# Kernel optimization log

Hardware: AMD Instinct MI355X
Metric: run time of the kernel (lower is better)

The kernel has to match this reference:

```python
"""Hybrid bidirectional encoder layer (Hymba-style parallel head groups).

One trunk layer = macaron SwiGLU half-step -> parallel token mixing (banded
windowed GQA with sink logits + bidirectional chunkwise retention) through one
combined input projection and one output projection -> macaron SwiGLU
half-step; then a final RMSNorm. The same parameter arrays are applied to two
request groups:
  x_prompt (BATCH, SEQ, D_MODEL)         -> y_prompt (BATCH, SEQ, D_MODEL)
  x_sample (DEC_BATCH, DEC_SEQ, D_MODEL) -> y_sample (DEC_BATCH, DEC_SEQ, D_MODEL)
"""
import jax, jax.numpy as jnp
from jax import lax

D_MODEL = 1024
BATCH = 4
SEQ = 8192
DEPTH = 1
DEC_BATCH = 8
DEC_SEQ = 2048

MIX_WIDTH = D_MODEL
ATTN_WIDTH = MIX_WIDTH // 2
RET_WIDTH = MIX_WIDTH - ATTN_WIDTH
ATTN_HEAD_DIM = 64
N_ATTN_HEADS = ATTN_WIDTH // ATTN_HEAD_DIM
N_KV_HEADS = 2
GQA_GROUP = N_ATTN_HEADS // N_KV_HEADS
WINDOW = 128
ATTN_BLOCK = 128
ROT_DIM = ATTN_HEAD_DIM // 4
ROPE_THETA = 500000.0
RET_HEAD_DIM = 128
N_RET_HEADS = RET_WIDTH // RET_HEAD_DIM
RET_CHUNK = 128
RET_ROT_THETA = 10000.0
D_FF = 2816
EPS = 1e-6
NEG_BIG = -1e30
D_IN = (N_ATTN_HEADS * ATTN_HEAD_DIM + 2 * N_KV_HEADS * ATTN_HEAD_DIM
        + 4 * RET_WIDTH)


def _rmsnorm(x, g):
    xf = x.astype(jnp.float32)
    y = xf * lax.rsqrt(jnp.mean(xf * xf, axis=-1, keepdims=True) + EPS)
    return (y * g.astype(jnp.float32)).astype(x.dtype)


def _swiglu(x, w_gate, w_up, w_down):
    return (jax.nn.silu(x @ w_gate) * (x @ w_up)) @ w_down


def _rotate(x, cos, sin):
    half = x.shape[-1] // 2
    x1, x2 = x[..., :half], x[..., half:]
    return jnp.concatenate([x1 * cos - x2 * sin, x2 * cos + x1 * sin], axis=-1)


def _banded_sink_attention(q, k, v, sink):
    """q (B,S,Hq,d), k/v (B,S,Hkv,d), sink (Hq,). Each query attends to keys with
    |i-j| <= WINDOW plus a per-head sink logit in the softmax denominator."""
    B, S = q.shape[0], q.shape[1]
    C = ATTN_BLOCK
    NB = S // C
    d = ATTN_HEAD_DIM
    qb = q.reshape(B, NB, C, N_KV_HEADS, GQA_GROUP, d) * (d ** -0.5)
    pad = ((0, 0), (C, C), (0, 0), (0, 0))
    kp = jnp.pad(k, pad).reshape(B, NB + 2, C, N_KV_HEADS, d)
    vp = jnp.pad(v, pad).reshape(B, NB + 2, C, N_KV_HEADS, d)
    kw = jnp.concatenate([kp[:, :-2], kp[:, 1:-1], kp[:, 2:]], axis=2)
    vw = jnp.concatenate([vp[:, :-2], vp[:, 1:-1], vp[:, 2:]], axis=2)
    scores = jnp.einsum('bnqhgd,bnkhd->bnhgqk', qb, kw,
                        preferred_element_type=jnp.float32)
    qpos = jnp.arange(NB)[:, None] * C + jnp.arange(C)[None, :]
    kpos = jnp.arange(NB)[:, None] * C - C + jnp.arange(3 * C)[None, :]
    rel = kpos[:, None, :] - qpos[:, :, None]
    valid = (jnp.abs(rel) <= WINDOW) & (kpos >= 0)[:, None, :] & (kpos < S)[:, None, :]
    scores = jnp.where(valid[None, :, None, None], scores, NEG_BIG)
    sink_l = sink.astype(jnp.float32).reshape(N_KV_HEADS, GQA_GROUP)[None, None, :, :, None, None]
    m = jnp.maximum(jnp.max(scores, axis=-1, keepdims=True), sink_l)
    p = jnp.exp(scores - m)
    p = p / (jnp.sum(p, axis=-1, keepdims=True) + jnp.exp(sink_l - m))
    out = jnp.einsum('bnhgqk,bnkhd->bnqhgd', p.astype(v.dtype), vw)
    return out.reshape(B, S, N_ATTN_HEADS * d)


def _retention_one_direction(q, k, v, log_decay):
    """Chunkwise-recurrent retention, one direction (j <= i).
    q,k (B,H,S,dk), v (B,H,S,dv), log_decay (H,) negative. Returns float32 (B,H,S,dv)."""
    B, H, S, dk = q.shape
    dv = v.shape[-1]
    C = RET_CHUNK
    NC = S // C
    ld = log_decay.astype(jnp.float32)
    qc = q.astype(jnp.float32).reshape(B, H, NC, C, dk)
    kc = k.astype(jnp.float32).reshape(B, H, NC, C, dk)
    vc = v.astype(jnp.float32).reshape(B, H, NC, C, dv)
    idx = jnp.arange(C, dtype=jnp.float32)
    diff = idx[:, None] - idx[None, :]
    D = jnp.where(diff >= 0, jnp.exp(ld[:, None, None] * jnp.maximum(diff, 0.0)), 0.0)
    inner = jnp.einsum('bhnid,bhnjd->bhnij', qc, kc) * D[None, :, None]
    o_inner = jnp.einsum('bhnij,bhnje->bhnie', inner, vc)
    k_to_end = kc * jnp.exp(ld[:, None] * (C - 1.0 - idx))[None, :, None, :, None]
    kv_chunk = jnp.einsum('bhnjd,bhnje->nbhde', k_to_end, vc)
    chunk_decay = jnp.exp(ld * C)[None, :, None, None]

    def step(state, kv_n):
        return state * chunk_decay + kv_n, state

    _, states_prev = lax.scan(step, jnp.zeros((B, H, dk, dv), jnp.float32), kv_chunk)
    q_from_start = qc * jnp.exp(ld[:, None] * (idx + 1.0))[None, :, None, :, None]
    o_cross = jnp.einsum('bhnid,nbhde->bhnie', q_from_start, states_prev)
    return (o_inner + o_cross).reshape(B, H, S, dv)


def _layer(x, ffn1_norm, ffn1_w_gate, ffn1_w_up, ffn1_w_down, mix_norm, w_in,
           attn_sink, attn_out_norm, ret_log_decay_fwd, ret_log_decay_bwd, w_out,
           ffn2_norm, ffn2_w_gate, ffn2_w_up, ffn2_w_down):
    B, S, _ = x.shape
    h = x + 0.5 * _swiglu(_rmsnorm(x, ffn1_norm), ffn1_w_gate, ffn1_w_up, ffn1_w_down)

    u = _rmsnorm(h, mix_norm)
    proj = u @ w_in
    o1 = N_ATTN_HEADS * ATTN_HEAD_DIM
    o2 = o1 + N_KV_HEADS * ATTN_HEAD_DIM
    o3 = o2 + N_KV_HEADS * ATTN_HEAD_DIM
    o4 = o3 + RET_WIDTH
    o5 = o4 + RET_WIDTH
    o6 = o5 + RET_WIDTH
    aq, ak, av, rq, rk, rv, rg = jnp.split(proj, [o1, o2, o3, o4, o5, o6], axis=-1)

    pos = jnp.arange(S, dtype=jnp.float32)

    inv_a = ROPE_THETA ** (-jnp.arange(0, ROT_DIM, 2, dtype=jnp.float32) / ROT_DIM)
    ang_a = pos[:, None] * inv_a[None, :]
    cos_a = jnp.cos(ang_a)[None, :, None, :].astype(x.dtype)
    sin_a = jnp.sin(ang_a)[None, :, None, :].astype(x.dtype)
    aq = aq.reshape(B, S, N_ATTN_HEADS, ATTN_HEAD_DIM)
    ak = ak.reshape(B, S, N_KV_HEADS, ATTN_HEAD_DIM)
    av = av.reshape(B, S, N_KV_HEADS, ATTN_HEAD_DIM)
    aq = jnp.concatenate([_rotate(aq[..., :ROT_DIM], cos_a, sin_a), aq[..., ROT_DIM:]], axis=-1)
    ak = jnp.concatenate([_rotate(ak[..., :ROT_DIM], cos_a, sin_a), ak[..., ROT_DIM:]], axis=-1)
    attn_out = _rmsnorm(_banded_sink_attention(aq, ak, av, attn_sink), attn_out_norm)

    inv_r = RET_ROT_THETA ** (-jnp.linspace(0.0, 1.0, RET_HEAD_DIM // 2, dtype=jnp.float32))
    ang_r = pos[:, None] * inv_r[None, :]
    cos_r = jnp.cos(ang_r)[None, None].astype(x.dtype)
    sin_r = jnp.sin(ang_r)[None, None].astype(x.dtype)
    rq = rq.reshape(B, S, N_RET_HEADS, RET_HEAD_DIM).transpose(0, 2, 1, 3)
    rk = rk.reshape(B, S, N_RET_HEADS, RET_HEAD_DIM).transpose(0, 2, 1, 3)
    rv = rv.reshape(B, S, N_RET_HEADS, RET_HEAD_DIM).transpose(0, 2, 1, 3)
    rq = _rotate(rq, cos_r, sin_r)
    rk = _rotate(rk, cos_r, sin_r) * (RET_HEAD_DIM ** -0.5)
    ret_f = _retention_one_direction(rq, rk, rv, ret_log_decay_fwd)
    ret_b = jnp.flip(_retention_one_direction(jnp.flip(rq, 2), jnp.flip(rk, 2), jnp.flip(rv, 2),
                                              ret_log_decay_bwd), 2)
    ret = ret_f + ret_b
    mu = jnp.mean(ret, axis=-1, keepdims=True)
    var = jnp.mean(jnp.square(ret - mu), axis=-1, keepdims=True)
    ret = ((ret - mu) * lax.rsqrt(var + EPS)).astype(x.dtype)
    ret = ret.transpose(0, 2, 1, 3).reshape(B, S, RET_WIDTH)
    ret_out = jax.nn.silu(rg) * ret

    h = h + jnp.concatenate([attn_out, ret_out], axis=-1) @ w_out

    h = h + 0.5 * _swiglu(_rmsnorm(h, ffn2_norm), ffn2_w_gate, ffn2_w_up, ffn2_w_down)
    return h


def _trunk(x, ffn1_norm, ffn1_w_gate, ffn1_w_up, ffn1_w_down, mix_norm, w_in,
           attn_sink, attn_out_norm, ret_log_decay_fwd, ret_log_decay_bwd, w_out,
           ffn2_norm, ffn2_w_gate, ffn2_w_up, ffn2_w_down, final_norm):
    h = x
    for l in range(DEPTH):
        h = _layer(h, ffn1_norm[l], ffn1_w_gate[l], ffn1_w_up[l], ffn1_w_down[l],
                   mix_norm[l], w_in[l], attn_sink[l], attn_out_norm[l],
                   ret_log_decay_fwd[l], ret_log_decay_bwd[l], w_out[l],
                   ffn2_norm[l], ffn2_w_gate[l], ffn2_w_up[l], ffn2_w_down[l])
    return _rmsnorm(h, final_norm)


def setup_inputs(seed: int = 0) -> dict:
    key = jax.random.key(seed)
    ks = jax.random.split(key, 20)
    f32 = jnp.float32

    def w(k, shape, fan_in):
        return jax.random.normal(k, shape, f32) * (fan_in ** -0.5)

    def gain(k, shape):
        return 1.0 + 0.05 * jax.random.normal(k, shape, f32)

    base_decay = jnp.log1p(-jnp.exp2(-5.0 - jnp.arange(N_RET_HEADS, dtype=f32)))
    return {
        "x_prompt": jax.random.normal(ks[0], (BATCH, SEQ, D_MODEL), f32),
        "x_sample": jax.random.normal(ks[1], (DEC_BATCH, DEC_SEQ, D_MODEL), f32),
        "ffn1_norm": gain(ks[2], (DEPTH, D_MODEL)),
        "ffn1_w_gate": w(ks[3], (DEPTH, D_MODEL, D_FF), D_MODEL),
        "ffn1_w_up": w(ks[4], (DEPTH, D_MODEL, D_FF), D_MODEL),
        "ffn1_w_down": w(ks[5], (DEPTH, D_FF, D_MODEL), D_FF),
        "mix_norm": gain(ks[6], (DEPTH, D_MODEL)),
        "w_in": w(ks[7], (DEPTH, D_MODEL, D_IN), D_MODEL),
        "attn_sink": 0.5 * jax.random.normal(ks[8], (DEPTH, N_ATTN_HEADS), f32),
        "attn_out_norm": gain(ks[9], (DEPTH, ATTN_WIDTH)),
        "ret_log_decay_fwd": base_decay[None, :] * (1.0 + 0.05 * jax.random.normal(ks[10], (DEPTH, N_RET_HEADS), f32)),
        "ret_log_decay_bwd": base_decay[None, :] * (1.0 + 0.05 * jax.random.normal(ks[11], (DEPTH, N_RET_HEADS), f32)),
        "w_out": w(ks[12], (DEPTH, MIX_WIDTH, D_MODEL), MIX_WIDTH),
        "ffn2_norm": gain(ks[13], (DEPTH, D_MODEL)),
        "ffn2_w_gate": w(ks[14], (DEPTH, D_MODEL, D_FF), D_MODEL),
        "ffn2_w_up": w(ks[15], (DEPTH, D_MODEL, D_FF), D_MODEL),
        "ffn2_w_down": w(ks[16], (DEPTH, D_FF, D_MODEL), D_FF),
        "final_norm": gain(ks[17], (D_MODEL,)),
    }


def reference(x_prompt, x_sample, ffn1_norm, ffn1_w_gate, ffn1_w_up, ffn1_w_down,
              mix_norm, w_in, attn_sink, attn_out_norm, ret_log_decay_fwd,
              ret_log_decay_bwd, w_out, ffn2_norm, ffn2_w_gate, ffn2_w_up,
              ffn2_w_down, final_norm):
    y_prompt = _trunk(x_prompt, ffn1_norm, ffn1_w_gate, ffn1_w_up, ffn1_w_down, mix_norm,
                      w_in, attn_sink, attn_out_norm, ret_log_decay_fwd, ret_log_decay_bwd,
                      w_out, ffn2_norm, ffn2_w_gate, ffn2_w_up, ffn2_w_down, final_norm)
    y_sample = _trunk(x_sample, ffn1_norm, ffn1_w_gate, ffn1_w_up, ffn1_w_down, mix_norm,
                      w_in, attn_sink, attn_out_norm, ret_log_decay_fwd, ret_log_decay_bwd,
                      w_out, ffn2_norm, ffn2_w_gate, ffn2_w_up, ffn2_w_down, final_norm)
    return (y_prompt, y_sample)
```

## Files before the change

kernel.hip:

```cpp
#include <hip/hip_runtime.h>
#include <hip/hip_cooperative_groups.h>
#include <cstdio>
#include <cstdint>
namespace cg = cooperative_groups;
#ifndef MK_ONE_LAUNCH
#define MK_ONE_LAUNCH 0
#endif
namespace pg8 {
#define PG8_LAS __attribute__((address_space(3)))
typedef unsigned short bf16_t;
typedef short bf16x8 __attribute__((ext_vector_type(8)));
typedef float f32x4 __attribute__((ext_vector_type(4)));
typedef unsigned u32x4 __attribute__((ext_vector_type(4)));
constexpr int BM = 256, BK = 64, HALF = 128, HTB = HALF * BK * 2  , STAGE_BYTES = 8 * HTB, NXCD = 8, WGM = 8;

__host__ __device__ __forceinline__ int lds_byte(int r, int c) { const int st = (r >> 4) * 2 + (c >> 5), rr = r & 15, cc = c & 31, ob = rr * 64 + cc * 2; return st * 1024 + (ob ^ (((ob >> 9) & 1) << 5)); }
__host__ __device__ __forceinline__ void stage_rc(int b, int& R, int& C) { const int st = b / 1024, sb = b % 1024, swz = sb ^ (((sb >> 9) & 1) << 5); R = (st >> 1) * 16 + swz / 64; C = (st & 1) * 32 + (swz % 64) / 2; }
__host__ __device__ __forceinline__ int perm32(int rho) { const int n = rho >> 4, i = rho & 15; return 8 * (i >> 2) + 4 * n + (i & 3); }

struct Unit { int pm, pn; };
struct Gemm { const bf16_t* A; const bf16_t* Bt; int M, N, K; };

struct StaticOrder {
    int nM, nN, nwg, G, c;
    __host__ __device__ void init(int M, int N, int G_, int c_) { nM = M / BM; nN = N / BM; nwg = nM * nN; G = G_; c = c_; }
    __host__ __device__ bool next(int i, Unit& u) const {
        const long L = (long)i * G + c; if (L >= nwg) return false;
        int wgid = (int)L; { const int q = nwg / NXCD, r = nwg % NXCD, xcd = wgid % NXCD, off = wgid / NXCD; wgid = (xcd < r ? xcd * (q + 1) : r * (q + 1) + (xcd - r) * q) + off; }
        const int nig = WGM * nN, gid = wgid / nig, fm = gid * WGM, gsz = (nM - fm) < WGM ? (nM - fm) : WGM;
        u.pm = fm + ((wgid % nig) % gsz); u.pn = (wgid % nig) / gsz; return true;
    }
    __device__ __forceinline__ void a_ready(const Unit&) const {}
    __device__ __forceinline__ void done(const Unit&) const {}
};

__device__ __forceinline__ unsigned cvt_pk_bf16(float lo, float hi) { unsigned r; asm volatile("v_cvt_pk_bf16_f32 %0, %1, %2" : "=v"(r) : "v"(lo), "v"(hi)); return r; }
typedef float f32x2 __attribute__((ext_vector_type(2)));
template <class Epi, class Sched, bool ALIGN_EPI = false, bool SP2 = false>
__device__ __forceinline__ void gemm_phase(PG8_LAS unsigned char* lds, const Gemm g, const Sched& S, const Epi& E) {
    const int tid = threadIdx.x, wid = __builtin_amdgcn_readfirstlane(tid >> 6), lane = tid & 63, wr = wid >> 2, wc = wid & 3, fr = lane & 15, fq = lane >> 4;
    const int K = g.K, nt = K / BK;
    unsigned voffA[2], voffB[2];
#pragma unroll
    for (int i = 0; i < 2; ++i) { int R, C; stage_rc(tid * 16 + i * 8192, R, C); const int Rb = Epi::PERM ? ((R & ~31) + perm32(R & 31)) : R;
        voffA[i] = (unsigned)(R * K + C) * 2u; voffB[i] = (unsigned)(Rb * K + C) * 2u; }
    const size_t kstep = (size_t)(BK * 2);
    const size_t hstep = (size_t)HALF * K * 2;
    const size_t tstep = 2 * hstep;
    const unsigned ldsw = (unsigned)wid * 1024u;
    const int aoff = lds_byte(wr * 64 + fr, fq * 8), boff = lds_byte(wc * 32 + fr, fq * 8);
#define PG8_SA(b, h) (((b) * 2 + (h)) * HTB)
#define PG8_SB(b, h) ((4 + (b) * 2 + (h)) * HTB)
#define PG8_STAGE(bufoff, gbase, voff) do { _Pragma("unroll") for (int _i = 0; _i < 2; ++_i) \
        __builtin_amdgcn_global_load_lds((const unsigned*)((const char*)(gbase) + (voff)[_i]), (PG8_LAS unsigned*)(lds + (bufoff) + ldsw + _i * 8192), 16, 0, 0); } while (0)
#define PG8_LDA(dst, b, h) do { _Pragma("unroll") for (int m = 0; m < 4; ++m) _Pragma("unroll") for (int k = 0; k < 2; ++k) dst[m][k] = *(const PG8_LAS bf16x8*)(lds + PG8_SA(b, h) + aoff + m * 2048 + k * 1024); } while (0)
#define PG8_LDB(dst, b, h) do { _Pragma("unroll") for (int n = 0; n < 2; ++n) _Pragma("unroll") for (int k = 0; k < 2; ++k) dst[n][k] = *(const PG8_LAS bf16x8*)(lds + PG8_SB(b, h) + boff + n * 2048 + k * 1024); } while (0)
#define PG8_MMA(ai, bj, At, Bt) do { __builtin_amdgcn_s_setprio(1); _Pragma("unroll") for (int m = 0; m < 4; ++m) _Pragma("unroll") for (int n = 0; n < 2; ++n) _Pragma("unroll") for (int k = 0; k < 2; ++k) \
        acc[ai][bj][m][n] = __builtin_amdgcn_mfma_f32_16x16x32_bf16(Bt[n][k], At[m][k], acc[ai][bj][m][n], 0, 0, 0); __builtin_amdgcn_s_setprio(0); } while (0)
#define PG8_WAIT_V(n) asm volatile("s_waitcnt vmcnt(" #n ")" ::: "memory")
#define PG8_WAIT_L(n) asm volatile("s_waitcnt lgkmcnt(" #n ")" ::: "memory")
#define PG8_BAR __builtin_amdgcn_s_barrier()
#define PG8_SCHED __builtin_amdgcn_sched_barrier(0)
    Unit cur, nxt; int ui = 0;
    if (!S.next(0, cur)) return;
    f32x4 acc[2][2][4][2];
#pragma unroll
    for (int a = 0; a < 2; ++a)
#pragma unroll
        for (int b = 0; b < 2; ++b)
#pragma unroll
            for (int m = 0; m < 4; ++m)
#pragma unroll
                for (int n = 0; n < 2; ++n) acc[a][b][m][n] = (f32x4){0.f, 0.f, 0.f, 0.f};
    bf16x8 At[4][2], B0[2][2], B1[2][2];
    const char* cA = (const char*)g.A + (size_t)cur.pm * tstep; const char* cB = (const char*)g.Bt + (size_t)cur.pn * tstep;
    S.a_ready(cur);
    if constexpr (SP2) {
        PG8_STAGE(PG8_SB(0, 0), cB, voffB); PG8_STAGE(PG8_SB(0, 1), cB + hstep, voffB); PG8_STAGE(PG8_SA(0, 0), cA, voffA); PG8_STAGE(PG8_SA(0, 1), cA + hstep, voffA);
        if (wr == 1) PG8_BAR;
        PG8_WAIT_V(2); PG8_BAR;
        PG8_STAGE(PG8_SB(1, 0), cB + kstep, voffB); PG8_STAGE(PG8_SA(1, 0), cA + kstep, voffA); PG8_STAGE(PG8_SB(1, 1), cB + hstep + kstep, voffB);
        PG8_WAIT_V(6); PG8_BAR;
    } else {
        PG8_STAGE(PG8_SB(0, 0), cB, voffB); PG8_STAGE(PG8_SA(0, 0), cA, voffA); PG8_STAGE(PG8_SB(0, 1), cB + hstep, voffB); PG8_STAGE(PG8_SA(0, 1), cA + hstep, voffA);
        if (wr == 1) PG8_BAR;
        PG8_WAIT_V(4); PG8_BAR;
        PG8_STAGE(PG8_SB(1, 0), cB + kstep, voffB); PG8_STAGE(PG8_SA(1, 0), cA + kstep, voffA); PG8_STAGE(PG8_SB(1, 1), cB + hstep + kstep, voffB);
        PG8_WAIT_V(6); PG8_BAR;
    }
    for (;;) {
        const bool has_next = S.next(ui + 1, nxt);
        const char* nA = has_next ? (const char*)g.A + (size_t)nxt.pm * tstep : cA; const char* nB = has_next ? (const char*)g.Bt + (size_t)nxt.pn * tstep : cB;
        for (int t = 0; t < nt; t += 2) {
            const bool last = (t == nt - 2);
            const char* a1 = cA + (size_t)(t + 1) * kstep;
            const char* a2 = last ? nA : cA + (size_t)(t + 2) * kstep; const char* b2 = last ? nB : cB + (size_t)(t + 2) * kstep;
            const char* a3 = a2 + kstep; const char* b3 = b2 + kstep;
            if (last && has_next) S.a_ready(nxt);
            if constexpr (SP2) {
            PG8_LDB(B0, 0, 0); PG8_LDB(B1, 0, 1); PG8_SCHED; PG8_LDA(At, 0, 0); PG8_STAGE(PG8_SA(1, 1), a1 + hstep, voffA);
            PG8_WAIT_V(8); PG8_WAIT_L(0); PG8_BAR; PG8_MMA(0, 0, At, B0); PG8_MMA(0, 1, At, B1); PG8_BAR; PG8_SCHED;
            PG8_LDA(At, 0, 1); PG8_STAGE(PG8_SB(0, 0), b2, voffB); PG8_STAGE(PG8_SB(0, 1), b2 + hstep, voffB); PG8_STAGE(PG8_SA(0, 0), a2, voffA);
            PG8_WAIT_V(8); PG8_WAIT_L(0); PG8_BAR; PG8_MMA(1, 0, At, B0); PG8_MMA(1, 1, At, B1); PG8_BAR; PG8_SCHED;
            PG8_LDB(B0, 1, 0); PG8_LDB(B1, 1, 1); PG8_SCHED; PG8_LDA(At, 1, 0); PG8_STAGE(PG8_SA(0, 1), a2 + hstep, voffA);
            PG8_WAIT_V(8); PG8_WAIT_L(0); PG8_BAR; PG8_MMA(0, 0, At, B0); PG8_MMA(0, 1, At, B1); PG8_BAR; PG8_SCHED;
            PG8_LDA(At, 1, 1); PG8_STAGE(PG8_SB(1, 0), b3, voffB); PG8_STAGE(PG8_SB(1, 1), b3 + hstep, voffB); PG8_STAGE(PG8_SA(1, 0), a3, voffA);
            PG8_WAIT_V(8); PG8_WAIT_L(0); PG8_BAR; PG8_MMA(1, 0, At, B0); PG8_MMA(1, 1, At, B1); PG8_BAR; PG8_SCHED;
            } else {
            PG8_LDB(B0, 0, 0); PG8_SCHED; PG8_LDA(At, 0, 0); PG8_STAGE(PG8_SA(1, 1), a1 + hstep, voffA);
            PG8_WAIT_L(8); PG8_BAR; PG8_WAIT_L(0); PG8_MMA(0, 0, At, B0); PG8_BAR; PG8_SCHED;
            PG8_LDB(B1, 0, 1); PG8_STAGE(PG8_SB(0, 0), b2, voffB);
            PG8_BAR; PG8_WAIT_L(0); PG8_MMA(0, 1, At, B1); PG8_BAR;
            PG8_LDA(At, 0, 1); PG8_STAGE(PG8_SA(0, 0), a2, voffA);
            PG8_BAR; PG8_WAIT_L(0); PG8_MMA(1, 0, At, B0); PG8_BAR; PG8_SCHED;
            PG8_STAGE(PG8_SB(0, 1), b2 + hstep, voffB);
            PG8_WAIT_V(6); PG8_BAR; PG8_MMA(1, 1, At, B1); PG8_BAR;
            PG8_LDB(B0, 1, 0); PG8_SCHED; PG8_LDA(At, 1, 0); PG8_STAGE(PG8_SA(0, 1), a2 + hstep, voffA);
            PG8_WAIT_L(8); PG8_BAR; PG8_WAIT_L(0); PG8_MMA(0, 0, At, B0); PG8_BAR; PG8_SCHED;
            PG8_LDB(B1, 1, 1); PG8_STAGE(PG8_SB(1, 0), b3, voffB);
            PG8_BAR; PG8_WAIT_L(0); PG8_MMA(0, 1, At, B1); PG8_BAR;
            PG8_LDA(At, 1, 1); PG8_STAGE(PG8_SA(1, 0), a3, voffA);
            PG8_BAR; PG8_WAIT_L(0); PG8_MMA(1, 0, At, B0); PG8_BAR; PG8_SCHED;
            PG8_STAGE(PG8_SB(1, 1), b3 + hstep, voffB);
            PG8_WAIT_V(6); PG8_BAR; PG8_MMA(1, 1, At, B1); PG8_BAR;
            }
        }
        if constexpr (ALIGN_EPI) { if (wr == 0) PG8_BAR; }
        if constexpr (!Epi::AFTER_DRAIN) { E(acc, cur, wr, wc, fr, fq); S.done(cur); }
        if (!has_next) break;
#pragma unroll
        for (int a = 0; a < 2; ++a)
#pragma unroll
            for (int b = 0; b < 2; ++b)
#pragma unroll
                for (int m = 0; m < 4; ++m)
#pragma unroll
                    for (int n = 0; n < 2; ++n) acc[a][b][m][n] = (f32x4){0.f, 0.f, 0.f, 0.f};
        cur = nxt; cA = nA; cB = nB; ++ui;
        if constexpr (ALIGN_EPI) { if (wr == 1) PG8_BAR; }
    }
    PG8_WAIT_V(0);
    if constexpr (!ALIGN_EPI) { if (wr == 0) PG8_BAR; }
    PG8_BAR;
    if constexpr (Epi::AFTER_DRAIN) { E.fused(acc, cur, wr, wc, fr, fq, lds, wid, lane); S.done(cur); }
#undef PG8_SA
#undef PG8_SB
#undef PG8_STAGE
#undef PG8_LDA
#undef PG8_LDB
#undef PG8_MMA
#undef PG8_WAIT_V
#undef PG8_WAIT_L
#undef PG8_BAR
#undef PG8_SCHED
}
}

#ifndef PG8_SP2
#define PG8_SP2 true
#endif
#ifndef PG8_ALIGN
#define PG8_ALIGN true
#endif

#define LAS __attribute__((address_space(3)))
using pg8::bf16_t; using pg8::bf16x8; using pg8::f32x4; using pg8::u32x4;
typedef float f32x2_t __attribute__((ext_vector_type(2)));
typedef __bf16 bf16x2_t __attribute__((ext_vector_type(2)));
__device__ __forceinline__ unsigned cvt_pk_bf16(float lo, float hi) { f32x2_t v = {lo, hi}; bf16x2_t b = __builtin_convertvector(v, bf16x2_t); return __builtin_bit_cast(unsigned, b); }
typedef unsigned u32x2 __attribute__((ext_vector_type(2)));
constexpr int T = 49152, TP = 32768, D = 1024, FF = 2816, DIN = 2816, NTHR = 512;
constexpr float EPS = 1e-6f;
constexpr size_t MiB = 1u << 20;
constexpr size_t WU = (size_t)2816 * 1024 * 2;
constexpr size_t WS_WGU1 = 0, WS_WD1 = 2 * WU, WS_WIN = 3 * WU, WS_WOUT = 4 * WU, WS_WGU2 = WS_WOUT + 2 * MiB, WS_WD2 = WS_WGU2 + 2 * WU;
constexpr size_t WS_TABR = WS_WD2 + WU, WS_TABA = WS_TABR + 8192 * 64 * 8, WS_SSQ = WS_TABA + 8192 * 8 * 8;
constexpr size_t WS_ACTA = 48 * MiB, WS_ACTB = 144 * MiB, WS_HID = 240 * MiB, WS_END = 504 * MiB;
static_assert(WS_SSQ + (size_t)T * 16 * 4 <= WS_ACTA, "ws map");
static_assert(WS_ACTA + (size_t)T * D * 2 <= WS_ACTB && WS_ACTB + (size_t)T * D * 2 <= WS_HID && WS_HID + (size_t)T * FF * 2 <= WS_END, "ws map");
constexpr int LDS_BYTES = 147456;

struct Params { const float* in[18]; float* out; unsigned char* ws; int ph_lo, ph_hi; };

__device__ __forceinline__ float silu_f(float x) { return x * __builtin_amdgcn_rcpf(1.0f + __builtin_amdgcn_exp2f(-1.4426950408889634f * x)); }
__device__ __forceinline__ float fexp(float x) { return __builtin_amdgcn_exp2f(1.4426950408889634f * x); }
__device__ __forceinline__ float bf2f(unsigned short b) { return __builtin_bit_cast(float, ((unsigned)b) << 16); }
__device__ __forceinline__ unsigned f2bf(float f) { unsigned u = __builtin_bit_cast(unsigned, f); return (u + 0x7fffu + ((u >> 16) & 1u)) >> 16; }
__device__ __forceinline__ unsigned pk2(float lo, float hi) { return f2bf(lo) | (f2bf(hi) << 16); }
__device__ __forceinline__ float wave_sum(float v) {
#pragma unroll
    for (int o = 1; o < 64; o <<= 1) v += __shfl_xor(v, o);
    return v;
}
__device__ __forceinline__ int row_pos(int row) { return row < TP ? (row & 8191) : (row & 2047); }
__device__ __forceinline__ float row_rstd(const float* ssq, int row, int fq) {
    const f32x4 p = *(const f32x4*)(ssq + (size_t)row * 16 + 4 * fq);
    float s = (p[0] + p[1]) + (p[2] + p[3]);
    s += __shfl_xor(s, 16); s += __shfl_xor(s, 32);
    return __builtin_amdgcn_rsqf(s * (1.0f / 1024.0f) + EPS);
}

template <bool SCALE> struct EpiSwiGLU {
    static constexpr bool PERM = true, AFTER_DRAIN = false;
    bf16_t* O; const float* ssq;
    __device__ __forceinline__ void operator()(const f32x4 (&acc)[2][2][4][2], const pg8::Unit& u, int wr, int wc, int fr, int fq) const {
        const int row0 = u.pm * 256 + wr * 64 + fr, col0 = u.pn * 128 + wc * 32 + 8 * fq;
#pragma unroll
        for (int ai = 0; ai < 2; ++ai)
#pragma unroll
            for (int m = 0; m < 4; ++m) {
                const int row = row0 + ai * 128 + m * 16;
                float r = 1.f; if (SCALE) r = row_rstd(ssq, row, fq);
                const f32x4 g0 = acc[ai][0][m][0] * r, g1 = acc[ai][0][m][1] * r, u0 = acc[ai][1][m][0] * r, u1 = acc[ai][1][m][1] * r;
                u32x4 w;
                w.x = cvt_pk_bf16(silu_f(g0[0]) * u0[0], silu_f(g0[1]) * u0[1]); w.y = cvt_pk_bf16(silu_f(g0[2]) * u0[2], silu_f(g0[3]) * u0[3]);
                w.z = cvt_pk_bf16(silu_f(g1[0]) * u1[0], silu_f(g1[1]) * u1[1]); w.w = cvt_pk_bf16(silu_f(g1[2]) * u1[2], silu_f(g1[3]) * u1[3]);
                *(u32x4*)(O + (size_t)row * FF + col0) = w;
            }
    }
};
template <bool WB, bool WS> struct EpiResid {
    static constexpr bool PERM = true, AFTER_DRAIN = false;
    const float* res0; const float* res1; float* out; bf16_t* outb; float* ssq; float scale;
    __device__ __forceinline__ void operator()(const f32x4 (&acc)[2][2][4][2], const pg8::Unit& u, int wr, int wc, int fr, int fq) const {
        const int row0 = u.pm * 256 + wr * 64 + fr, col0 = u.pn * 256 + wc * 32 + 8 * fq;
        const float* rb = (u.pm * 256 < TP) ? res0 : res1;
#pragma unroll
        for (int ai = 0; ai < 2; ++ai)
#pragma unroll
            for (int m = 0; m < 4; ++m) {
                const int row = row0 + ai * 128 + m * 16; float ss = 0.f;
#pragma unroll
                for (int bj = 0; bj < 2; ++bj) {
                    const size_t off = (size_t)row * D + col0 + bj * 128;
                    const f32x4 x0 = *(const f32x4*)(rb + off), x1 = *(const f32x4*)(rb + off + 4);
                    const f32x4 v0 = x0 + acc[ai][bj][m][0] * scale, v1 = x1 + acc[ai][bj][m][1] * scale;
                    *(f32x4*)(out + off) = v0; *(f32x4*)(out + off + 4) = v1;
                    if (WB) { u32x4 w; w.x = cvt_pk_bf16(v0[0], v0[1]); w.y = cvt_pk_bf16(v0[2], v0[3]); w.z = cvt_pk_bf16(v1[0], v1[1]); w.w = cvt_pk_bf16(v1[2], v1[3]); *(u32x4*)(outb + off) = w; }
                    if (WS) ss += ((v0[0] * v0[0] + v0[1] * v0[1]) + (v0[2] * v0[2] + v0[3] * v0[3])) + ((v1[0] * v1[0] + v1[1] * v1[1]) + (v1[2] * v1[2] + v1[3] * v1[3]));
                }
                if (WS) { ss += __shfl_xor(ss, 16); ss += __shfl_xor(ss, 32); if (fq == 0) ssq[(size_t)row * 16 + u.pn * 4 + wc] = ss; }
            }
    }
};
struct EpiProj {
    static constexpr bool PERM = true, AFTER_DRAIN = false;
    bf16_t* O; const float* ssq; const float* tabA; const float* tabR;
    __device__ __forceinline__ void operator()(const f32x4 (&acc)[2][2][4][2], const pg8::Unit& u, int wr, int wc, int fr, int fq) const {
        const int row0 = u.pm * 256 + wr * 64 + fr, col0 = u.pn * 256 + wc * 32 + 8 * fq;
#pragma unroll
        for (int ai = 0; ai < 2; ++ai)
#pragma unroll
            for (int m = 0; m < 4; ++m) {
                const int row = row0 + ai * 128 + m * 16; const int pos = row_pos(row);
                const float r = row_rstd(ssq, row, fq);
#pragma unroll
                for (int bj = 0; bj < 2; ++bj) {
                    const int seg = 2 * u.pn + bj;
                    float sc = r; if (seg < 4) sc = r * 0.125f; if (seg >= 10 && seg < 14) sc = r * 0.08838834764831845f;
                    f32x4 v0 = acc[ai][bj][m][0] * sc, v1 = acc[ai][bj][m][1] * sc;
                    const bool rotA = (seg <= 4) && ((wc & 1) == 0) && (fq < 2), rotR = (seg >= 6 && seg < 14);
                    if (rotA || rotR) {
                        const float* tp = rotA ? (tabA + ((size_t)pos * 8 + 4 * fq) * 2) : (tabR + ((size_t)pos * 64 + 16 * wc + 4 * fq) * 2);
                        const f32x4 t0 = *(const f32x4*)tp, t1 = *(const f32x4*)(tp + 4);
                        const float c[4] = {t0[0], t0[2], t1[0], t1[2]}, s[4] = {t0[1], t0[3], t1[1], t1[3]};
#pragma unroll
                        for (int j = 0; j < 4; ++j) { const float x1 = v0[j], x2 = v1[j]; v0[j] = x1 * c[j] - x2 * s[j]; v1[j] = x2 * c[j] + x1 * s[j]; }
                    }
                    u32x4 w; w.x = cvt_pk_bf16(v0[0], v0[1]); w.y = cvt_pk_bf16(v0[2], v0[3]); w.z = cvt_pk_bf16(v1[0], v1[1]); w.w = cvt_pk_bf16(v1[2], v1[3]);
                    *(u32x4*)(O + (size_t)row * DIN + col0 + bj * 128) = w;
                }
            }
    }
};

__device__ __forceinline__ void p0_item(const float* W, int ldw, int sc, const float* gain, int gain_lim, bf16_t* WT, int K, int n0, int k0, LAS float* scr, int lane) {
#pragma unroll 8
    for (int i = 0; i < 32; ++i) { const int kk = 2 * i + (lane >> 5), k = k0 + kk; float v = W[(size_t)k * ldw + sc]; if (gain && k < gain_lim) v *= gain[k]; scr[kk * 33 + (lane & 31)] = v; }
    asm volatile("s_waitcnt lgkmcnt(0)" ::: "memory");
    const int c = lane & 7;
#pragma unroll
    for (int j = 0; j < 4; ++j) { const int n = (lane >> 3) + 8 * j; const LAS float* s = scr + (8 * c) * 33 + n;
        u32x4 o; o.x = pk2(s[0 * 33], s[1 * 33]); o.y = pk2(s[2 * 33], s[3 * 33]); o.z = pk2(s[4 * 33], s[5 * 33]); o.w = pk2(s[6 * 33], s[7 * 33]);
        *(u32x4*)(WT + (size_t)(n0 + n) * K + k0 + 8 * c) = o; }
    asm volatile("s_waitcnt lgkmcnt(0)" ::: "memory");
}
__device__ __forceinline__ int win_srccol(int n) {
    if (n < 640) { const int p = n & 63; if (p < 16) return (n - p) + ((p & 3) | ((p & 4) << 1) | ((p & 8) >> 1)); return n; }
    if (n >= 768 && n < 1792) { const int p = (n - 768) & 127, q = p >> 3, nn = (p >> 2) & 1, j = p & 3; return (n - p) + nn * 64 + 4 * q + j; }
    return n;
}
__device__ __forceinline__ void p0_prologue(const Params& p, LAS unsigned char* lds, int G) {
    const int tid = threadIdx.x, lane = tid & 63, wave = tid >> 6;
    LAS float* scr = (LAS float*)(lds + wave * 16384);
    const int gw = blockIdx.x * 8 + wave, NGW = G * 8;
    constexpr int I_GU = 16 * 176, I_D = 44 * 32, I_IN = 16 * 88, I_OUT = 16 * 32;
    constexpr int NITEMS = 2 * I_GU + 2 * I_D + I_IN + I_OUT;
    for (int it = gw; it < NITEMS; it += NGW) {
        int r = it;
        if (r < 2 * I_GU) {
            const int which = r / I_GU; r -= which * I_GU; const int nb = r % 176, kb = r / 176, n0 = nb * 32;
            const int pn = n0 >> 8, q = n0 & 255, bj = q >> 7, hid = pn * 128 + (q & 127) + (lane & 31);
            const float* W = which == 0 ? (bj ? p.in[4] : p.in[3]) : (bj ? p.in[15] : p.in[14]);
            p0_item(W, FF, hid, which == 0 ? nullptr : p.in[13], 1 << 30, (bf16_t*)(p.ws + (which == 0 ? WS_WGU1 : WS_WGU2)), D, n0, kb * 64, scr, lane); continue; }
        r -= 2 * I_GU;
        if (r < 2 * I_D) {
            const int which = r / I_D; r -= which * I_D; const int nb = r % 32, kb = r / 32, n0 = nb * 32;
            p0_item(which == 0 ? p.in[5] : p.in[16], D, n0 + (lane & 31), nullptr, 0, (bf16_t*)(p.ws + (which == 0 ? WS_WD1 : WS_WD2)), FF, n0, kb * 64, scr, lane); continue; }
        r -= 2 * I_D;
        if (r < I_IN) { const int nb = r % 88, kb = r / 88, n0 = nb * 32;
            p0_item(p.in[7], DIN, win_srccol(n0 + (lane & 31)), p.in[6], 1 << 30, (bf16_t*)(p.ws + WS_WIN), D, n0, kb * 64, scr, lane); continue; }
        r -= I_IN;
        { const int nb = r % 32, kb = r / 32, n0 = nb * 32;
            p0_item(p.in[12], D, n0 + (lane & 31), p.in[9], 512, (bf16_t*)(p.ws + WS_WOUT), D, n0, kb * 64, scr, lane); }
    }
    bf16_t* XN = (bf16_t*)(p.ws + WS_ACTA);
    const f32x4* gp = (const f32x4*)p.in[2] + lane;
    for (int row = gw; row < T; row += NGW) {
        const float* xrow = row < TP ? p.in[0] + (size_t)row * D : p.in[1] + (size_t)(row - TP) * D;
        const f32x4* xr = (const f32x4*)xrow + lane; f32x4 v[4]; float s = 0.f;
#pragma unroll
        for (int j = 0; j < 4; ++j) { v[j] = xr[64 * j]; s += (v[j][0] * v[j][0] + v[j][1] * v[j][1]) + (v[j][2] * v[j][2] + v[j][3] * v[j][3]); }
        const float rstd = __builtin_amdgcn_rsqf(wave_sum(s) * (1.f / D) + EPS);
        u32x2* o8 = (u32x2*)(XN + (size_t)row * D) + lane;
#pragma unroll
        for (int j = 0; j < 4; ++j) { const f32x4 g = gp[64 * j]; u32x2 w; w.x = pk2(v[j][0] * rstd * g[0], v[j][1] * rstd * g[1]); w.y = pk2(v[j][2] * rstd * g[2], v[j][3] * rstd * g[3]); o8[64 * j] = w; }
    }
    float* tabR = (float*)(p.ws + WS_TABR); float* tabA = (float*)(p.ws + WS_TABA);
    for (int idx = blockIdx.x * NTHR + tid; idx < 8192 * 72; idx += G * NTHR) {
        const int pos = idx / 72, f = idx - pos * 72;
        const float inv = f < 64 ? exp2f(-13.287712379549449f * ((float)f * (1.0f / 63.0f))) : exp2f(-18.931568569324174f * ((float)(2 * (f - 64)) * (1.0f / 16.0f)));
        double rev = (double)pos * (double)inv * 0.15915494309189535; rev -= __builtin_rint(rev);
        const float frv = (float)rev, c = __builtin_amdgcn_cosf(frv), s = __builtin_amdgcn_sinf(frv);
        float* o = f < 64 ? tabR + ((size_t)pos * 64 + f) * 2 : tabA + ((size_t)pos * 8 + (f - 64)) * 2;
        o[0] = c; o[1] = s;
    }
}

#define MMA16(b, a, c) __builtin_amdgcn_mfma_f32_16x16x32_bf16((b), (a), (c), 0, 0, 0)
#define LDS16(ptr) (*(const LAS bf16x8*)(ptr))

__device__ __forceinline__ void attn_phase(const Params& p, LAS unsigned char* lds, int G) {
    const int tid = threadIdx.x, lane = tid & 63, wave = tid >> 6, fr = lane & 15, fq = lane >> 4;
    const bf16_t* proj = (const bf16_t*)(p.ws + WS_HID); bf16_t* mix = (bf16_t*)(p.ws + WS_ACTB);
    LAS bf16_t* Kl = (LAS bf16_t*)lds;
    LAS bf16_t* Vt = (LAS bf16_t*)(lds + 18432);
    LAS bf16_t* Pl = (LAS bf16_t*)(lds + 36864 + wave * 9216);
    LAS float* stat = (LAS float*)(lds + 110592);
    const int h = wave, kvh = h >> 2;
    const float sink = p.in[8][h];
    for (int unit = blockIdx.x; unit < T / 64; unit += G) {
        const int row0 = unit * 64;
        int sstart, send; if (row0 < TP) { sstart = row0 & ~8191; send = sstart + 8192; } else { sstart = TP + ((row0 - TP) & ~2047); send = sstart + 2048; }
        bf16x8 qf[4][2];
#pragma unroll
        for (int m = 0; m < 4; ++m)
#pragma unroll
            for (int k = 0; k < 2; ++k) qf[m][k] = *(const bf16x8*)(proj + (size_t)(row0 + 16 * m + fr) * DIN + h * 64 + 32 * k + 8 * fq);
        f32x4 o[4][4]; float mrow[4], lrow[4];
#pragma unroll
        for (int m = 0; m < 4; ++m) { mrow[m] = sink; lrow[m] = 1.f;
#pragma unroll
            for (int n = 0; n < 4; ++n) o[m][n] = (f32x4){0.f, 0.f, 0.f, 0.f}; }
        for (int kb = 0; kb < 5; ++kb) {
            const int kstart = row0 - 128 + 64 * kb;
            if (kstart < sstart || kstart >= send) continue;
            __syncthreads();
#pragma unroll
            for (int i = 0; i < 2; ++i) {
                const int id = tid + NTHR * i, kv = id >> 9, key = (id >> 3) & 63, dch = id & 7;
                const bf16_t* src = proj + (size_t)(kstart + key) * DIN + 512 + kv * 64 + dch * 8;
                const u32x4 kq = *(const u32x4*)src, vq = *(const u32x4*)(src + 128);
                *(LAS u32x4*)(Kl + (kv * 64 + key) * 72 + dch * 8) = kq;
                LAS bf16_t* vd = Vt + (kv * 64 + dch * 8) * 72 + key;
                vd[0 * 72] = (bf16_t)(vq.x & 0xffffu); vd[1 * 72] = (bf16_t)(vq.x >> 16); vd[2 * 72] = (bf16_t)(vq.y & 0xffffu); vd[3 * 72] = (bf16_t)(vq.y >> 16);
                vd[4 * 72] = (bf16_t)(vq.z & 0xffffu); vd[5 * 72] = (bf16_t)(vq.z >> 16); vd[6 * 72] = (bf16_t)(vq.w & 0xffffu); vd[7 * 72] = (bf16_t)(vq.w >> 16);
            }
            __syncthreads();
            f32x4 s[4][4];
#pragma unroll
            for (int n = 0; n < 4; ++n) {
                const bf16x8 b0 = LDS16(Kl + (kvh * 64 + 16 * n + fr) * 72 + 8 * fq), b1 = LDS16(Kl + (kvh * 64 + 16 * n + fr) * 72 + 32 + 8 * fq);
#pragma unroll
                for (int m = 0; m < 4; ++m) { f32x4 a = (f32x4){0.f, 0.f, 0.f, 0.f}; a = MMA16(b0, qf[m][0], a); a = MMA16(b1, qf[m][1], a); s[m][n] = a; }
            }
#pragma unroll
            for (int m = 0; m < 4; ++m) {
                const int i = row0 + 16 * m + fr; float mx = mrow[m];
#pragma unroll
                for (int n = 0; n < 4; ++n)
#pragma unroll
                    for (int e = 0; e < 4; ++e) { const int j = kstart + 16 * n + 4 * fq + e, dlt = i - j; const bool valid = (dlt <= 128) && (dlt >= -128); const float sv = valid ? s[m][n][e] : -1e30f; s[m][n][e] = sv; mx = fmaxf(mx, sv); }
                mx = fmaxf(mx, __shfl_xor(mx, 16)); mx = fmaxf(mx, __shfl_xor(mx, 32));
                const float alpha = fexp(mrow[m] - mx); mrow[m] = mx; float ps = 0.f;
#pragma unroll
                for (int n = 0; n < 4; ++n) {
                    f32x4 pv;
#pragma unroll
                    for (int e = 0; e < 4; ++e) { pv[e] = fexp(s[m][n][e] - mx); ps += pv[e]; }
                    u32x2 w; w.x = cvt_pk_bf16(pv[0], pv[1]); w.y = cvt_pk_bf16(pv[2], pv[3]);
                    *(LAS u32x2*)(Pl + (16 * m + fr) * 72 + 16 * n + 4 * fq) = w;
                    o[m][n] = o[m][n] * alpha;
                }
                ps += __shfl_xor(ps, 16); ps += __shfl_xor(ps, 32);
                lrow[m] = lrow[m] * alpha + ps;
            }
            asm volatile("s_waitcnt lgkmcnt(0)" ::: "memory");
#pragma unroll
            for (int n = 0; n < 4; ++n) {
                const bf16x8 b0 = LDS16(Vt + (kvh * 64 + 16 * n + fr) * 72 + 8 * fq), b1 = LDS16(Vt + (kvh * 64 + 16 * n + fr) * 72 + 32 + 8 * fq);
#pragma unroll
                for (int m = 0; m < 4; ++m) { const bf16x8 a0 = LDS16(Pl + (16 * m + fr) * 72 + 8 * fq), a1 = LDS16(Pl + (16 * m + fr) * 72 + 32 + 8 * fq);
                    o[m][n] = MMA16(b0, a0, o[m][n]); o[m][n] = MMA16(b1, a1, o[m][n]); }
            }
        }
#pragma unroll
        for (int m = 0; m < 4; ++m) { const float inv = 1.0f / lrow[m]; float ss = 0.f;
#pragma unroll
            for (int n = 0; n < 4; ++n) { o[m][n] = o[m][n] * inv; ss += (o[m][n][0] * o[m][n][0] + o[m][n][1] * o[m][n][1]) + (o[m][n][2] * o[m][n][2] + o[m][n][3] * o[m][n][3]); }
            ss += __shfl_xor(ss, 16); ss += __shfl_xor(ss, 32);
            if (fq == 0) stat[h * 64 + 16 * m + fr] = ss; }
        __syncthreads();
#pragma unroll
        for (int m = 0; m < 4; ++m) { float tot = 0.f;
#pragma unroll
            for (int hh = 0; hh < 8; ++hh) tot += stat[hh * 64 + 16 * m + fr];
            const float rn = __builtin_amdgcn_rsqf(tot * (1.0f / 512.0f) + EPS);
#pragma unroll
            for (int n = 0; n < 4; ++n) { const f32x4 v = o[m][n] * rn; u32x2 w; w.x = cvt_pk_bf16(v[0], v[1]); w.y = cvt_pk_bf16(v[2], v[3]);
                *(u32x2*)(mix + (size_t)(row0 + 16 * m + fr) * D + h * 64 + 16 * n + 4 * fq) = w; } }
        __syncthreads();
    }
}

__device__ __forceinline__ void ret_kv_phase(const Params& p, LAS unsigned char* lds, int G) {
    const int tid = threadIdx.x, lane = tid & 63, wave = tid >> 6, fr = lane & 15, fq = lane >> 4;
    const bf16_t* proj = (const bf16_t*)(p.ws + WS_HID); bf16_t* kvbuf = (bf16_t*)(p.ws + WS_ACTA);
    LAS bf16_t* Vt = (LAS bf16_t*)lds; LAS bf16_t* Ktf = (LAS bf16_t*)(lds + 34816); LAS bf16_t* Ktb = (LAS bf16_t*)(lds + 69632);
    for (int unit = blockIdx.x; unit < (T / 128) * 4; unit += G) {
        const int c = unit >> 2, h = unit & 3, row0 = c * 128;
        const float ldf = p.in[10][h], ldb = p.in[11][h];
        __syncthreads();
#pragma unroll
        for (int i = 0; i < 4; ++i) {
            const int id = tid + NTHR * i, tok = id >> 4, dch = id & 15;
            const bf16_t* src = proj + (size_t)(row0 + tok) * DIN + 1280 + h * 128 + dch * 8;
            const u32x4 kq = *(const u32x4*)src, vq = *(const u32x4*)(src + 512);
            const float wf = fexp(ldf * (float)(127 - tok)), wb = fexp(ldb * (float)tok);
            const unsigned kw[4] = {kq.x, kq.y, kq.z, kq.w}, vw[4] = {vq.x, vq.y, vq.z, vq.w};
#pragma unroll
            for (int jj = 0; jj < 8; ++jj) {
                const unsigned short kb16 = (unsigned short)((jj & 1) ? (kw[jj >> 1] >> 16) : (kw[jj >> 1] & 0xffffu)), vb16 = (unsigned short)((jj & 1) ? (vw[jj >> 1] >> 16) : (vw[jj >> 1] & 0xffffu));
                const float kf = bf2f(kb16); const int o = (dch * 8 + jj) * 136 + tok;
                Vt[o] = vb16; Ktf[o] = (bf16_t)f2bf(kf * wf); Ktb[o] = (bf16_t)f2bf(kf * wb);
            }
        }
        __syncthreads();
        const int dir = wave >> 2, mt0 = (wave & 3) * 2; LAS bf16_t* Kt = dir ? Ktb : Ktf;
        f32x4 acc[2][8];
#pragma unroll
        for (int mi = 0; mi < 2; ++mi)
#pragma unroll
            for (int n = 0; n < 8; ++n) acc[mi][n] = (f32x4){0.f, 0.f, 0.f, 0.f};
#pragma unroll
        for (int k = 0; k < 4; ++k) {
            const bf16x8 a0 = LDS16(Vt + ((mt0 + 0) * 16 + fr) * 136 + 32 * k + 8 * fq), a1 = LDS16(Vt + ((mt0 + 1) * 16 + fr) * 136 + 32 * k + 8 * fq);
#pragma unroll
            for (int n = 0; n < 8; ++n) { const bf16x8 b = LDS16(Kt + (16 * n + fr) * 136 + 32 * k + 8 * fq); acc[0][n] = MMA16(b, a0, acc[0][n]); acc[1][n] = MMA16(b, a1, acc[1][n]); }
        }
        bf16_t* dst = kvbuf + ((size_t)(c * 4 + h) * 2 + dir) * 16384;
#pragma unroll
        for (int mi = 0; mi < 2; ++mi)
#pragma unroll
            for (int n = 0; n < 8; ++n) { u32x2 w; w.x = cvt_pk_bf16(acc[mi][n][0], acc[mi][n][1]); w.y = cvt_pk_bf16(acc[mi][n][2], acc[mi][n][3]);
                *(u32x2*)(dst + ((mt0 + mi) * 16 + fr) * 128 + 16 * n + 4 * fq) = w; }
    }
}

__device__ __forceinline__ void ret_scan_phase(const Params& p, int G) {
    bf16_t* kvbuf = (bf16_t*)(p.ws + WS_ACTA);
    const int nthr = G * NTHR;
    for (int t = blockIdx.x * NTHR + threadIdx.x; t < 131072; t += nthr) {
        {
            const int e4 = t & 4095, sdh = t >> 12, dir = sdh & 1, h = (sdh >> 1) & 3, b = sdh >> 3, c0 = 64 * b;
            const float Dk = fexp((dir ? p.in[11][h] : p.in[10][h]) * 128.0f);
            float st[4] = {0.f, 0.f, 0.f, 0.f};
#pragma unroll 8
            for (int step = 0; step < 64; ++step) {
                const int c = dir ? (c0 + 63 - step) : (c0 + step);
                u32x2* ptr = (u32x2*)(kvbuf + ((size_t)(c * 4 + h) * 2 + dir) * 16384 + e4 * 4);
                const u32x2 v = *ptr; u32x2 w; w.x = pk2(st[0], st[1]); w.y = pk2(st[2], st[3]); *ptr = w;
                st[0] = st[0] * Dk + bf2f((unsigned short)(v.x & 0xffffu)); st[1] = st[1] * Dk + bf2f((unsigned short)(v.x >> 16));
                st[2] = st[2] * Dk + bf2f((unsigned short)(v.y & 0xffffu)); st[3] = st[3] * Dk + bf2f((unsigned short)(v.y >> 16));
            }
        }
        {
            const int e8 = t & 2047, sdh = t >> 11, dir = sdh & 1, h = (sdh >> 1) & 3, b = sdh >> 3, c0 = 256 + 16 * b;
            const float Dk = fexp((dir ? p.in[11][h] : p.in[10][h]) * 128.0f);
            float st[8] = {0.f, 0.f, 0.f, 0.f, 0.f, 0.f, 0.f, 0.f};
#pragma unroll 4
            for (int step = 0; step < 16; ++step) {
                const int c = dir ? (c0 + 15 - step) : (c0 + step);
                u32x4* ptr = (u32x4*)(kvbuf + ((size_t)(c * 4 + h) * 2 + dir) * 16384 + e8 * 8);
                const u32x4 v = *ptr; u32x4 w; w.x = pk2(st[0], st[1]); w.y = pk2(st[2], st[3]); w.z = pk2(st[4], st[5]); w.w = pk2(st[6], st[7]); *ptr = w;
                const unsigned vv[4] = {v.x, v.y, v.z, v.w};
#pragma unroll
                for (int q = 0; q < 4; ++q) { st[2 * q] = st[2 * q] * Dk + bf2f((unsigned short)(vv[q] & 0xffffu)); st[2 * q + 1] = st[2 * q + 1] * Dk + bf2f((unsigned short)(vv[q] >> 16)); }
            }
        }
    }
}

__device__ __forceinline__ void ret_out_phase(const Params& p, LAS unsigned char* lds, int G) {
    const int tid = threadIdx.x, lane = tid & 63, wave = tid >> 6, fr = lane & 15, fq = lane >> 4;
    const bf16_t* proj = (const bf16_t*)(p.ws + WS_HID); const bf16_t* kvbuf = (const bf16_t*)(p.ws + WS_ACTA); bf16_t* mix = (bf16_t*)(p.ws + WS_ACTB);
    LAS bf16_t* Ql = (LAS bf16_t*)lds; LAS bf16_t* Kl = (LAS bf16_t*)(lds + 34816); LAS bf16_t* Vt = (LAS bf16_t*)(lds + 69632); LAS bf16_t* Pl = (LAS bf16_t*)(lds + 104448);
    for (int unit = blockIdx.x; unit < (T / 128) * 4; unit += G) {
        const int c = unit >> 2, h = unit & 3, row0 = c * 128;
        const float ldf = p.in[10][h], ldb = p.in[11][h];
        __syncthreads();
#pragma unroll
        for (int i = 0; i < 4; ++i) {
            const int id = tid + NTHR * i, tok = id >> 4, dch = id & 15;
            const bf16_t* src = proj + (size_t)(row0 + tok) * DIN + 768 + h * 128 + dch * 8;
            const u32x4 qq = *(const u32x4*)src, kq = *(const u32x4*)(src + 512), vq = *(const u32x4*)(src + 1024);
            *(LAS u32x4*)(Ql + tok * 136 + dch * 8) = qq; *(LAS u32x4*)(Kl + tok * 136 + dch * 8) = kq;
            LAS bf16_t* vd = Vt + (dch * 8) * 136 + tok;
            vd[0 * 136] = (bf16_t)(vq.x & 0xffffu); vd[1 * 136] = (bf16_t)(vq.x >> 16); vd[2 * 136] = (bf16_t)(vq.y & 0xffffu); vd[3 * 136] = (bf16_t)(vq.y >> 16);
            vd[4 * 136] = (bf16_t)(vq.z & 0xffffu); vd[5 * 136] = (bf16_t)(vq.z >> 16); vd[6 * 136] = (bf16_t)(vq.w & 0xffffu); vd[7 * 136] = (bf16_t)(vq.w >> 16);
        }
        __syncthreads();
        const int il = 16 * wave + fr;
        bf16x8 qa[4];
#pragma unroll
        for (int k = 0; k < 4; ++k) qa[k] = LDS16(Ql + il * 136 + 32 * k + 8 * fq);
        f32x4 o1[8];
        {
            f32x4 s[8];
#pragma unroll
            for (int n = 0; n < 8; ++n) { s[n] = (f32x4){0.f, 0.f, 0.f, 0.f};
#pragma unroll
                for (int k = 0; k < 4; ++k) s[n] = MMA16(LDS16(Kl + (16 * n + fr) * 136 + 32 * k + 8 * fq), qa[k], s[n]); }
#pragma unroll
            for (int n = 0; n < 8; ++n) { f32x4 pv;
#pragma unroll
                for (int e = 0; e < 4; ++e) { const int j = 16 * n + 4 * fq + e, dlt = il - j; const float mk = dlt > 0 ? fexp(ldf * (float)dlt) : (dlt < 0 ? fexp(ldb * (float)(-dlt)) : 2.0f); pv[e] = s[n][e] * mk; }
                u32x2 w; w.x = cvt_pk_bf16(pv[0], pv[1]); w.y = cvt_pk_bf16(pv[2], pv[3]);
                *(LAS u32x2*)(Pl + il * 136 + 16 * n + 4 * fq) = w; }
            asm volatile("s_waitcnt lgkmcnt(0)" ::: "memory");
            bf16x8 pa[4];
#pragma unroll
            for (int k = 0; k < 4; ++k) pa[k] = LDS16(Pl + il * 136 + 32 * k + 8 * fq);
#pragma unroll
            for (int n = 0; n < 8; ++n) { o1[n] = (f32x4){0.f, 0.f, 0.f, 0.f};
#pragma unroll
                for (int k = 0; k < 4; ++k) o1[n] = MMA16(LDS16(Vt + (16 * n + fr) * 136 + 32 * k + 8 * fq), pa[k], o1[n]); }
        }
        __syncthreads();
        {
            const bf16_t* sf = kvbuf + ((size_t)(c * 4 + h) * 2) * 16384;
#pragma unroll
            for (int i = 0; i < 4; ++i) { const int id = tid + NTHR * i, dv = id >> 4, dch = id & 15;
                *(LAS u32x4*)(Kl + dv * 136 + dch * 8) = *(const u32x4*)(sf + dv * 128 + dch * 8);
                *(LAS u32x4*)(Pl + dv * 136 + dch * 8) = *(const u32x4*)(sf + 16384 + dv * 128 + dch * 8); }
        }
        __syncthreads();
        {
            const float ef = fexp(ldf * (float)(il + 1)), eb = fexp(ldb * (float)(128 - il));
#pragma unroll
            for (int n = 0; n < 8; ++n) { f32x4 a = (f32x4){0.f, 0.f, 0.f, 0.f}, b = (f32x4){0.f, 0.f, 0.f, 0.f};
#pragma unroll
                for (int k = 0; k < 4; ++k) { a = MMA16(LDS16(Kl + (16 * n + fr) * 136 + 32 * k + 8 * fq), qa[k], a); b = MMA16(LDS16(Pl + (16 * n + fr) * 136 + 32 * k + 8 * fq), qa[k], b); }
                o1[n] = o1[n] + a * ef + b * eb; }
        }
        float sm = 0.f;
#pragma unroll
        for (int n = 0; n < 8; ++n) sm += (o1[n][0] + o1[n][1]) + (o1[n][2] + o1[n][3]);
        sm += __shfl_xor(sm, 16); sm += __shfl_xor(sm, 32);
        const float mu = sm * (1.0f / 128.0f); float sq = 0.f;
#pragma unroll
        for (int n = 0; n < 8; ++n) { o1[n] = o1[n] - mu; sq += (o1[n][0] * o1[n][0] + o1[n][1] * o1[n][1]) + (o1[n][2] * o1[n][2] + o1[n][3] * o1[n][3]); }
        sq += __shfl_xor(sq, 16); sq += __shfl_xor(sq, 32);
        const float rs = __builtin_amdgcn_rsqf(sq * (1.0f / 128.0f) + EPS);
        const bf16_t* gsrc = proj + (size_t)(row0 + il) * DIN + 2304 + h * 128 + 4 * fq;
        bf16_t* dst = mix + (size_t)(row0 + il) * D + 512 + h * 128 + 4 * fq;
#pragma unroll
        for (int n = 0; n < 8; ++n) { const u32x2 g = *(const u32x2*)(gsrc + 16 * n);
            const float g0 = bf2f((unsigned short)(g.x & 0xffffu)), g1 = bf2f((unsigned short)(g.x >> 16)), g2 = bf2f((unsigned short)(g.y & 0xffffu)), g3 = bf2f((unsigned short)(g.y >> 16));
            u32x2 w; w.x = cvt_pk_bf16(silu_f(g0) * o1[n][0] * rs, silu_f(g1) * o1[n][1] * rs); w.y = cvt_pk_bf16(silu_f(g2) * o1[n][2] * rs, silu_f(g3) * o1[n][3] * rs);
            *(u32x2*)(dst + 16 * n) = w; }
    }
}

__device__ __forceinline__ void final_norm_phase(const Params& p, int G) {
    const int lane = threadIdx.x & 63, wave = threadIdx.x >> 6; const int gw = blockIdx.x * 8 + wave, NGW = G * 8;
    const f32x4* gp = (const f32x4*)p.in[17] + lane;
    for (int row = gw; row < T; row += NGW) {
        f32x4* xr = (f32x4*)(p.out + (size_t)row * D) + lane; f32x4 v[4]; float s = 0.f;
#pragma unroll
        for (int j = 0; j < 4; ++j) { v[j] = xr[64 * j]; s += (v[j][0] * v[j][0] + v[j][1] * v[j][1]) + (v[j][2] * v[j][2] + v[j][3] * v[j][3]); }
        const float rstd = __builtin_amdgcn_rsqf(wave_sum(s) * (1.f / D) + EPS);
#pragma unroll
        for (int j = 0; j < 4; ++j) xr[64 * j] = v[j] * rstd * gp[64 * j];
    }
}

constexpr int NPHASE = 11;
__global__ void __launch_bounds__(NTHR, 2) mk_fwd(Params p) {
    extern __shared__ __attribute__((aligned(16))) unsigned char lds_raw[];
    LAS unsigned char* lds = (LAS unsigned char*)lds_raw;
    const int G = gridDim.x, lo = p.ph_lo, hi = p.ph_hi;
    cg::grid_group grid = cg::this_grid();
#define IN(k) (lo <= (k) && (k) < hi)
#define SEAM(k) do { if (IN(k) && IN((k) + 1)) grid.sync(); } while (0)
    bf16_t* ACTA = (bf16_t*)(p.ws + WS_ACTA); bf16_t* ACTB = (bf16_t*)(p.ws + WS_ACTB); bf16_t* HID = (bf16_t*)(p.ws + WS_HID);
    float* SSQ = (float*)(p.ws + WS_SSQ);
    if (IN(0)) { p0_prologue(p, lds, G); }
    SEAM(0);
    if (IN(1)) {
        pg8::Gemm g{ACTA, (const bf16_t*)(p.ws + WS_WGU1), T, 2 * FF, D}; pg8::StaticOrder S; S.init(T, 2 * FF, G, (int)blockIdx.x);
        EpiSwiGLU<false> E{HID, nullptr};
        pg8::gemm_phase<EpiSwiGLU<false>, pg8::StaticOrder, PG8_ALIGN, PG8_SP2>(lds, g, S, E);
    }
    SEAM(1);
    if (IN(2)) {
        pg8::Gemm g{HID, (const bf16_t*)(p.ws + WS_WD1), T, D, FF}; pg8::StaticOrder S; S.init(T, D, G, (int)blockIdx.x);
        EpiResid<true, true> E{p.in[0], p.in[1] - (size_t)TP * D, p.out, ACTA, SSQ, 0.5f};
        pg8::gemm_phase<EpiResid<true, true>, pg8::StaticOrder, PG8_ALIGN, PG8_SP2>(lds, g, S, E);
    }
    SEAM(2);
    if (IN(3)) {
        pg8::Gemm g{ACTA, (const bf16_t*)(p.ws + WS_WIN), T, DIN, D}; pg8::StaticOrder S; S.init(T, DIN, G, (int)blockIdx.x);
        EpiProj E{HID, SSQ, (const float*)(p.ws + WS_TABA), (const float*)(p.ws + WS_TABR)};
        pg8::gemm_phase<EpiProj, pg8::StaticOrder, PG8_ALIGN, PG8_SP2>(lds, g, S, E);
    }
    SEAM(3);
    if (IN(4)) { attn_phase(p, lds, G); ret_kv_phase(p, lds, G); }
    SEAM(4);
    if (IN(5)) { ret_scan_phase(p, G); }
    SEAM(5);
    if (IN(6)) { ret_out_phase(p, lds, G); }
    SEAM(6);
    if (IN(7)) {
        __syncthreads();
        pg8::Gemm g{ACTB, (const bf16_t*)(p.ws + WS_WOUT), T, D, D}; pg8::StaticOrder S; S.init(T, D, G, (int)blockIdx.x);
        EpiResid<true, true> E{p.out, p.out, p.out, ACTA, SSQ, 1.0f};
        pg8::gemm_phase<EpiResid<true, true>, pg8::StaticOrder, PG8_ALIGN, PG8_SP2>(lds, g, S, E);
    }
    SEAM(7);
    if (IN(8)) {
        pg8::Gemm g{ACTA, (const bf16_t*)(p.ws + WS_WGU2), T, 2 * FF, D}; pg8::StaticOrder S; S.init(T, 2 * FF, G, (int)blockIdx.x);
        EpiSwiGLU<true> E{HID, SSQ};
        pg8::gemm_phase<EpiSwiGLU<true>, pg8::StaticOrder, PG8_ALIGN, PG8_SP2>(lds, g, S, E);
    }
    SEAM(8);
    if (IN(9)) {
        pg8::Gemm g{HID, (const bf16_t*)(p.ws + WS_WD2), T, D, FF}; pg8::StaticOrder S; S.init(T, D, G, (int)blockIdx.x);
        EpiResid<false, false> E{p.out, p.out, p.out, nullptr, nullptr, 0.5f};
        pg8::gemm_phase<EpiResid<false, false>, pg8::StaticOrder, PG8_ALIGN, PG8_SP2>(lds, g, S, E);
    }
    SEAM(9);
    if (IN(10)) { final_norm_phase(p, G); }
#undef IN
#undef SEAM
}

extern "C" void kernel_launch(void* const* d_in, const int* in_sizes, int n_in, void* d_out, int out_size, void* d_ws, size_t ws_size, hipStream_t stream) {
    static int grid = 0;
    if (grid == 0) {
        if (n_in != 18 || out_size != T * D || ws_size < WS_END) { fprintf(stderr, "kernel_launch: unexpected shapes (n_in %d, out %d, ws %zu)\n", n_in, out_size, ws_size); grid = -1; return; }
        int dev = 0, cus = 0, per_cu = 0;
        if (hipGetDevice(&dev) != hipSuccess || hipDeviceGetAttribute(&cus, hipDeviceAttributeMultiprocessorCount, dev) != hipSuccess) { grid = -1; return; }
        if (hipFuncSetAttribute((const void*)mk_fwd, hipFuncAttributeMaxDynamicSharedMemorySize, LDS_BYTES) != hipSuccess) { fprintf(stderr, "kernel_launch: hipFuncSetAttribute failed\n"); grid = -1; return; }
        if (hipOccupancyMaxActiveBlocksPerMultiprocessor(&per_cu, (const void*)mk_fwd, NTHR, LDS_BYTES) != hipSuccess || per_cu < 1) { fprintf(stderr, "kernel_launch: occupancy query says %d\n", per_cu); per_cu = 1; }
        (void)hipGetLastError();
        grid = cus;
    }
    if (grid < 0) return;
    Params a{};
    for (int i = 0; i < 18; ++i) a.in[i] = (const float*)d_in[i];
    a.out = (float*)d_out; a.ws = (unsigned char*)d_ws;
#if MK_ONE_LAUNCH
    a.ph_lo = 0; a.ph_hi = NPHASE;
    void* args[] = {&a};
    hipError_t e = hipLaunchCooperativeKernel((const void*)mk_fwd, dim3(grid), dim3(NTHR), args, LDS_BYTES, stream);
    if (e != hipSuccess) fprintf(stderr, "kernel_launch: cooperative launch failed: %s (grid %d)\n", hipGetErrorString(e), grid);
#else
    for (int ph = 0; ph < NPHASE; ++ph) { a.ph_lo = ph; a.ph_hi = ph + 1; hipLaunchKernelGGL(mk_fwd, dim3(grid), dim3(NTHR), LDS_BYTES, stream, a); }
#endif
}
```

Before: 2.752 ms.

## Switch to single cooperative launch with XCD barriers and chained GEMM phases

Turns on the one-launch cooperative path and replaces grid.sync with custom per-XCD atomic barriers. GEMM phases now use a chain order with per-row-block ready counters, so dependent GEMMs can start before the whole previous phase ends. It also fuses the final RMSNorm into the last GEMM epilogue, computes RoPE sin/cos inline instead of from precomputed tables, batches rstd loads, keeps the residual in bf16, and adds transpose LDS reads in attention. Spin-waits with bail-out limits risk hangs or silent wrong results if the residency assumptions fail, and the bf16 residual changes precision.

New measurement: 2.274 ms. 1.21x faster.

```diff
diff --git a/kernel.hip b/kernel.hip
--- a/kernel.hip
+++ b/kernel.hip
@@ -3,8 +3,14 @@
 #include <cstdio>
 #include <cstdint>
 namespace cg = cooperative_groups;
+#ifndef DUP
+#define DUP 0
+#endif
+#ifndef MK_CHAIN
+#define MK_CHAIN 1
+#endif
 #ifndef MK_ONE_LAUNCH
-#define MK_ONE_LAUNCH 0
+#define MK_ONE_LAUNCH 1
 #endif
 namespace pg8 {
 #define PG8_LAS __attribute__((address_space(3)))
@@ -200,17 +206,25 @@
     return __builtin_amdgcn_rsqf(s * (1.0f / 1024.0f) + EPS);
 }
 
+__device__ __forceinline__ void row_rstd8(const float* ssq, int row0, int fq, float (&r)[8]) {
+    f32x4 pp[8];
+#pragma unroll
+    for (int q = 0; q < 8; ++q) pp[q] = *(const f32x4*)(ssq + (size_t)(row0 + (q >> 2) * 128 + (q & 3) * 16) * 16 + 4 * fq);
+#pragma unroll
+    for (int q = 0; q < 8; ++q) { float s = (pp[q][0] + pp[q][1]) + (pp[q][2] + pp[q][3]); s += __shfl_xor(s, 16); s += __shfl_xor(s, 32); r[q] = __builtin_amdgcn_rsqf(s * (1.0f / 1024.0f) + EPS); }
+}
 template <bool SCALE> struct EpiSwiGLU {
     static constexpr bool PERM = true, AFTER_DRAIN = false;
     bf16_t* O; const float* ssq;
     __device__ __forceinline__ void operator()(const f32x4 (&acc)[2][2][4][2], const pg8::Unit& u, int wr, int wc, int fr, int fq) const {
         const int row0 = u.pm * 256 + wr * 64 + fr, col0 = u.pn * 128 + wc * 32 + 8 * fq;
+        float rr[8]; if (SCALE) row_rstd8(ssq, row0, fq, rr);
 #pragma unroll
         for (int ai = 0; ai < 2; ++ai)
 #pragma unroll
             for (int m = 0; m < 4; ++m) {
                 const int row = row0 + ai * 128 + m * 16;
-                float r = 1.f; if (SCALE) r = row_rstd(ssq, row, fq);
+                float r = 1.f; if (SCALE) r = rr[ai * 4 + m];
                 const f32x4 g0 = acc[ai][0][m][0] * r, g1 = acc[ai][0][m][1] * r, u0 = acc[ai][1][m][0] * r, u1 = acc[ai][1][m][1] * r;
                 u32x4 w;
                 w.x = cvt_pk_bf16(silu_f(g0[0]) * u0[0], silu_f(g0[1]) * u0[1]); w.y = cvt_pk_bf16(silu_f(g0[2]) * u0[2], silu_f(g0[3]) * u0[3]);
@@ -219,53 +233,64 @@
             }
     }
 };
-template <bool WB, bool WS> struct EpiResid {
+template <bool RB, bool OF, bool OB, bool WS> struct EpiResid {
     static constexpr bool PERM = true, AFTER_DRAIN = false;
-    const float* res0; const float* res1; float* out; bf16_t* outb; float* ssq; float scale;
+    const float* res0; const float* res1; const bf16_t* resb; float* out; bf16_t* outb; float* ssq; float scale;
     __device__ __forceinline__ void operator()(const f32x4 (&acc)[2][2][4][2], const pg8::Unit& u, int wr, int wc, int fr, int fq) const {
         const int row0 = u.pm * 256 + wr * 64 + fr, col0 = u.pn * 256 + wc * 32 + 8 * fq;
         const float* rb = (u.pm * 256 < TP) ? res0 : res1;
 #pragma unroll
         for (int ai = 0; ai < 2; ++ai)
 #pragma unroll
-            for (int m = 0; m < 4; ++m) {
-                const int row = row0 + ai * 128 + m * 16; float ss = 0.f;
-#pragma unroll
-                for (int bj = 0; bj < 2; ++bj) {
-                    const size_t off = (size_t)row * D + col0 + bj * 128;
-                    const f32x4 x0 = *(const f32x4*)(rb + off), x1 = *(const f32x4*)(rb + off + 4);
-                    const f32x4 v0 = x0 + acc[ai][bj][m][0] * scale, v1 = x1 + acc[ai][bj][m][1] * scale;
-                    *(f32x4*)(out + off) = v0; *(f32x4*)(out + off + 4) = v1;
-                    if (WB) { u32x4 w; w.x = cvt_pk_bf16(v0[0], v0[1]); w.y = cvt_pk_bf16(v0[2], v0[3]); w.z = cvt_pk_bf16(v1[0], v1[1]); w.w = cvt_pk_bf16(v1[2], v1[3]); *(u32x4*)(outb + off) = w; }
-                    if (WS) ss += ((v0[0] * v0[0] + v0[1] * v0[1]) + (v0[2] * v0[2] + v0[3] * v0[3])) + ((v1[0] * v1[0] + v1[1] * v1[1]) + (v1[2] * v1[2] + v1[3] * v1[3]));
-                }
-                if (WS) { ss += __shfl_xor(ss, 16); ss += __shfl_xor(ss, 32); if (fq == 0) ssq[(size_t)row * 16 + u.pn * 4 + wc] = ss; }
+            for (int mp = 0; mp < 2; ++mp) {
+                f32x4 x[2][2][2];
+#pragma unroll
+                for (int mq = 0; mq < 2; ++mq)
+#pragma unroll
+                    for (int bj = 0; bj < 2; ++bj) { const size_t off = (size_t)(row0 + ai * 128 + (2 * mp + mq) * 16) * D + col0 + bj * 128;
+                        if (RB) { const u32x4 r = *(const u32x4*)(resb + off);
+                            x[mq][bj][0] = (f32x4){__builtin_bit_cast(float, r.x << 16), __builtin_bit_cast(float, r.x & 0xffff0000u), __builtin_bit_cast(float, r.y << 16), __builtin_bit_cast(float, r.y & 0xffff0000u)};
+                            x[mq][bj][1] = (f32x4){__builtin_bit_cast(float, r.z << 16), __builtin_bit_cast(float, r.z & 0xffff0000u), __builtin_bit_cast(float, r.w << 16), __builtin_bit_cast(float, r.w & 0xffff0000u)}; }
+                        else { x[mq][bj][0] = *(const f32x4*)(rb + off); x[mq][bj][1] = *(const f32x4*)(rb + off + 4); } }
+#pragma unroll
+                for (int mq = 0; mq < 2; ++mq) { const int m = 2 * mp + mq, row = row0 + ai * 128 + m * 16; float ss = 0.f;
+#pragma unroll
+                    for (int bj = 0; bj < 2; ++bj) { const size_t off = (size_t)row * D + col0 + bj * 128;
+                        const f32x4 v0 = x[mq][bj][0] + acc[ai][bj][m][0] * scale, v1 = x[mq][bj][1] + acc[ai][bj][m][1] * scale;
+                        if (OF) { *(f32x4*)(out + off) = v0; *(f32x4*)(out + off + 4) = v1; }
+                        if (OB) { u32x4 w; w.x = cvt_pk_bf16(v0[0], v0[1]); w.y = cvt_pk_bf16(v0[2], v0[3]); w.z = cvt_pk_bf16(v1[0], v1[1]); w.w = cvt_pk_bf16(v1[2], v1[3]); *(u32x4*)(outb + off) = w; }
+                        if (WS) ss += ((v0[0] * v0[0] + v0[1] * v0[1]) + (v0[2] * v0[2] + v0[3] * v0[3])) + ((v1[0] * v1[0] + v1[1] * v1[1]) + (v1[2] * v1[2] + v1[3] * v1[3])); }
+                    if (WS) { ss += __shfl_xor(ss, 16); ss += __shfl_xor(ss, 32); if (fq == 0) ssq[(size_t)row * 16 + u.pn * 4 + wc] = ss; } }
             }
     }
 };
 struct EpiProj {
     static constexpr bool PERM = true, AFTER_DRAIN = false;
-    bf16_t* O; const float* ssq; const float* tabA; const float* tabR;
+    bf16_t* O; const float* ssq;
     __device__ __forceinline__ void operator()(const f32x4 (&acc)[2][2][4][2], const pg8::Unit& u, int wr, int wc, int fr, int fq) const {
         const int row0 = u.pm * 256 + wr * 64 + fr, col0 = u.pn * 256 + wc * 32 + 8 * fq;
+        float rr[8]; row_rstd8(ssq, row0, fq, rr);
+        float fa[4], fr4[4];
+#pragma unroll
+        for (int j = 0; j < 4; ++j) { fa[j] = 0.15915494309189535f * exp2f(-18.931568569324174f * ((float)(2 * (4 * fq + j)) * (1.0f / 16.0f)));
+                                      fr4[j] = 0.15915494309189535f * exp2f(-13.287712379549449f * ((float)(16 * wc + 4 * fq + j) * (1.0f / 63.0f))); }
 #pragma unroll
         for (int ai = 0; ai < 2; ++ai)
 #pragma unroll
             for (int m = 0; m < 4; ++m) {
-                const int row = row0 + ai * 128 + m * 16; const int pos = row_pos(row);
-                const float r = row_rstd(ssq, row, fq);
+                const int row = row0 + ai * 128 + m * 16; const float pos = (float)row_pos(row);
+                const float r = rr[ai * 4 + m];
 #pragma unroll
                 for (int bj = 0; bj < 2; ++bj) {
                     const int seg = 2 * u.pn + bj;
                     float sc = r; if (seg < 4) sc = r * 0.125f; if (seg >= 10 && seg < 14) sc = r * 0.08838834764831845f;
                     f32x4 v0 = acc[ai][bj][m][0] * sc, v1 = acc[ai][bj][m][1] * sc;
                     const bool rotA = (seg <= 4) && ((wc & 1) == 0) && (fq < 2), rotR = (seg >= 6 && seg < 14);
-                    if (rotA || rotR) {
-                        const float* tp = rotA ? (tabA + ((size_t)pos * 8 + 4 * fq) * 2) : (tabR + ((size_t)pos * 64 + 16 * wc + 4 * fq) * 2);
-                        const f32x4 t0 = *(const f32x4*)tp, t1 = *(const f32x4*)(tp + 4);
-                        const float c[4] = {t0[0], t0[2], t1[0], t1[2]}, s[4] = {t0[1], t0[3], t1[1], t1[3]};
-#pragma unroll
-                        for (int j = 0; j < 4; ++j) { const float x1 = v0[j], x2 = v1[j]; v0[j] = x1 * c[j] - x2 * s[j]; v1[j] = x2 * c[j] + x1 * s[j]; }
+                    if (seg <= 4 || rotR) {
+#pragma unroll
+                        for (int j = 0; j < 4; ++j) { const float rev = pos * (rotR ? fr4[j] : fa[j]), fv = rev - __builtin_floorf(rev);
+                            const float c = (rotA || rotR) ? __builtin_amdgcn_cosf(fv) : 1.0f, sn = (rotA || rotR) ? __builtin_amdgcn_sinf(fv) : 0.0f;
+                            const float x1 = v0[j], x2 = v1[j]; v0[j] = x1 * c - x2 * sn; v1[j] = x2 * c + x1 * sn; }
                     }
                     u32x4 w; w.x = cvt_pk_bf16(v0[0], v0[1]); w.y = cvt_pk_bf16(v0[2], v0[3]); w.z = cvt_pk_bf16(v1[0], v1[1]); w.w = cvt_pk_bf16(v1[2], v1[3]);
                     *(u32x4*)(O + (size_t)row * DIN + col0 + bj * 128) = w;
@@ -274,9 +299,62 @@
     }
 };
 
+struct EpiFinal {
+    static constexpr bool PERM = true, AFTER_DRAIN = false;
+    const bf16_t* resb; float* out; float* xch; unsigned* cnt; const float* gain;
+    __device__ __forceinline__ void operator()(const f32x4 (&acc_)[2][2][4][2], const pg8::Unit& u, int wr, int wc, int fr, int fq) const {
+        f32x4 (&A)[2][2][4][2] = const_cast<f32x4 (&)[2][2][4][2]>(acc_);
+        const int row0 = u.pm * 256 + wr * 64 + fr, col0 = u.pn * 256 + wc * 32 + 8 * fq, lane = threadIdx.x & 63;
+#pragma unroll
+        for (int ai = 0; ai < 2; ++ai)
+#pragma unroll
+            for (int m = 0; m < 4; ++m) {
+                const int row = row0 + ai * 128 + m * 16; float ss = 0.f;
+#pragma unroll
+                for (int bj = 0; bj < 2; ++bj) {
+                    const size_t off = (size_t)row * D + col0 + bj * 128;
+                    const u32x4 r = *(const u32x4*)(resb + off);
+                    const f32x4 x0 = (f32x4){__builtin_bit_cast(float, r.x << 16), __builtin_bit_cast(float, r.x & 0xffff0000u), __builtin_bit_cast(float, r.y << 16), __builtin_bit_cast(float, r.y & 0xffff0000u)};
+                    const f32x4 x1 = (f32x4){__builtin_bit_cast(float, r.z << 16), __builtin_bit_cast(float, r.z & 0xffff0000u), __builtin_bit_cast(float, r.w << 16), __builtin_bit_cast(float, r.w & 0xffff0000u)};
+                    const f32x4 v0 = x0 + A[ai][bj][m][0] * 0.5f, v1 = x1 + A[ai][bj][m][1] * 0.5f;
+                    A[ai][bj][m][0] = v0; A[ai][bj][m][1] = v1;
+                    ss += ((v0[0] * v0[0] + v0[1] * v0[1]) + (v0[2] * v0[2] + v0[3] * v0[3])) + ((v1[0] * v1[0] + v1[1] * v1[1]) + (v1[2] * v1[2] + v1[3] * v1[3]));
+                }
+                ss += __shfl_xor(ss, 16); ss += __shfl_xor(ss, 32);
+                if (fq == 0) __hip_atomic_store(xch + (size_t)row * 16 + u.pn * 4 + wc, ss, __ATOMIC_RELAXED, __HIP_MEMORY_SCOPE_AGENT);
+            }
+        asm volatile("s_waitcnt vmcnt(0)" ::: "memory");
+        unsigned* cw = cnt + 64 * u.pm;
+        if (lane == 0) __hip_atomic_fetch_add(cw, 1u, __ATOMIC_RELAXED, __HIP_MEMORY_SCOPE_AGENT);
+        { unsigned spins = 0;
+          while ((unsigned)__builtin_amdgcn_readfirstlane(__hip_atomic_load(cw, __ATOMIC_RELAXED, __HIP_MEMORY_SCOPE_AGENT)) < 32u) { if (++spins > (1u << 22)) break; __builtin_amdgcn_s_sleep(2); } }
+        __builtin_amdgcn_fence(__ATOMIC_ACQUIRE, "agent");
+        asm volatile("s_waitcnt vmcnt(0)" ::: "memory");
+        f32x4 g[2][2];
+#pragma unroll
+        for (int bj = 0; bj < 2; ++bj) { g[bj][0] = *(const f32x4*)(gain + col0 + bj * 128); g[bj][1] = *(const f32x4*)(gain + col0 + bj * 128 + 4); }
+#pragma unroll
+        for (int ai = 0; ai < 2; ++ai)
+#pragma unroll
+            for (int m = 0; m < 4; ++m) {
+                const int row = row0 + ai * 128 + m * 16; const float* xp = xch + (size_t)row * 16 + 4 * fq;
+                float s = (__hip_atomic_load(xp + 0, __ATOMIC_RELAXED, __HIP_MEMORY_SCOPE_AGENT) + __hip_atomic_load(xp + 1, __ATOMIC_RELAXED, __HIP_MEMORY_SCOPE_AGENT))
+                        + (__hip_atomic_load(xp + 2, __ATOMIC_RELAXED, __HIP_MEMORY_SCOPE_AGENT) + __hip_atomic_load(xp + 3, __ATOMIC_RELAXED, __HIP_MEMORY_SCOPE_AGENT));
+                s += __shfl_xor(s, 16); s += __shfl_xor(s, 32);
+                const float rstd = __builtin_amdgcn_rsqf(s * (1.0f / 1024.0f) + EPS);
+#pragma unroll
+                for (int bj = 0; bj < 2; ++bj) { const size_t off = (size_t)row * D + col0 + bj * 128;
+                    *(f32x4*)(out + off) = A[ai][bj][m][0] * rstd * g[bj][0]; *(f32x4*)(out + off + 4) = A[ai][bj][m][1] * rstd * g[bj][1]; }
+            }
+    }
+};
+
 __device__ __forceinline__ void p0_item(const float* W, int ldw, int sc, const float* gain, int gain_lim, bf16_t* WT, int K, int n0, int k0, LAS float* scr, int lane) {
-#pragma unroll 8
-    for (int i = 0; i < 32; ++i) { const int kk = 2 * i + (lane >> 5), k = k0 + kk; float v = W[(size_t)k * ldw + sc]; if (gain && k < gain_lim) v *= gain[k]; scr[kk * 33 + (lane & 31)] = v; }
+    float wv[32];
+#pragma unroll
+    for (int i = 0; i < 32; ++i) { const int k = k0 + 2 * i + (lane >> 5); wv[i] = W[(size_t)k * ldw + sc]; }
+#pragma unroll
+    for (int i = 0; i < 32; ++i) { const int kk = 2 * i + (lane >> 5), k = k0 + kk; float v = wv[i]; if (gain && k < gain_lim) v *= gain[k]; scr[kk * 33 + (lane & 31)] = v; }
     asm volatile("s_waitcnt lgkmcnt(0)" ::: "memory");
     const int c = lane & 7;
 #pragma unroll
@@ -316,42 +394,53 @@
     }
     bf16_t* XN = (bf16_t*)(p.ws + WS_ACTA);
     const f32x4* gp = (const f32x4*)p.in[2] + lane;
-    for (int row = gw; row < T; row += NGW) {
-        const float* xrow = row < TP ? p.in[0] + (size_t)row * D : p.in[1] + (size_t)(row - TP) * D;
-        const f32x4* xr = (const f32x4*)xrow + lane; f32x4 v[4]; float s = 0.f;
-#pragma unroll
-        for (int j = 0; j < 4; ++j) { v[j] = xr[64 * j]; s += (v[j][0] * v[j][0] + v[j][1] * v[j][1]) + (v[j][2] * v[j][2] + v[j][3] * v[j][3]); }
-        const float rstd = __builtin_amdgcn_rsqf(wave_sum(s) * (1.f / D) + EPS);
-        u32x2* o8 = (u32x2*)(XN + (size_t)row * D) + lane;
-#pragma unroll
-        for (int j = 0; j < 4; ++j) { const f32x4 g = gp[64 * j]; u32x2 w; w.x = pk2(v[j][0] * rstd * g[0], v[j][1] * rstd * g[1]); w.y = pk2(v[j][2] * rstd * g[2], v[j][3] * rstd * g[3]); o8[64 * j] = w; }
-    }
-    float* tabR = (float*)(p.ws + WS_TABR); float* tabA = (float*)(p.ws + WS_TABA);
-    for (int idx = blockIdx.x * NTHR + tid; idx < 8192 * 72; idx += G * NTHR) {
-        const int pos = idx / 72, f = idx - pos * 72;
-        const float inv = f < 64 ? exp2f(-13.287712379549449f * ((float)f * (1.0f / 63.0f))) : exp2f(-18.931568569324174f * ((float)(2 * (f - 64)) * (1.0f / 16.0f)));
-        double rev = (double)pos * (double)inv * 0.15915494309189535; rev -= __builtin_rint(rev);
-        const float frv = (float)rev, c = __builtin_amdgcn_cosf(frv), s = __builtin_amdgcn_sinf(frv);
-        float* o = f < 64 ? tabR + ((size_t)pos * 64 + f) * 2 : tabA + ((size_t)pos * 8 + (f - 64)) * 2;
-        o[0] = c; o[1] = s;
+    for (int rb = gw * 4; rb < T; rb += NGW * 4) {
+        f32x4 v[4][4]; float s[4];
+#pragma unroll
+        for (int q = 0; q < 4; ++q) { const int row = rb + q; const float* xrow = row < TP ? p.in[0] + (size_t)row * D : p.in[1] + (size_t)(row - TP) * D; const f32x4* xr = (const f32x4*)xrow + lane;
+#pragma unroll
+            for (int j = 0; j < 4; ++j) v[q][j] = xr[64 * j]; }
+#pragma unroll
+        for (int q = 0; q < 4; ++q) { float a = 0.f;
+#pragma unroll
+            for (int j = 0; j < 4; ++j) a += (v[q][j][0] * v[q][j][0] + v[q][j][1] * v[q][j][1]) + (v[q][j][2] * v[q][j][2] + v[q][j][3] * v[q][j][3]);
+            s[q] = a; }
+#pragma unroll
+        for (int q = 0; q < 4; ++q) { const float rstd = __builtin_amdgcn_rsqf(wave_sum(s[q]) * (1.f / D) + EPS);
+            u32x2* o8 = (u32x2*)(XN + (size_t)(rb + q) * D) + lane;
+#pragma unroll
+            for (int j = 0; j < 4; ++j) { const f32x4 g = gp[64 * j]; u32x2 w; w.x = pk2(v[q][j][0] * rstd * g[0], v[q][j][1] * rstd * g[1]); w.y = pk2(v[q][j][2] * rstd * g[2], v[q][j][3] * rstd * g[3]); o8[64 * j] = w; } }
     }
 }
 
 #define MMA16(b, a, c) __builtin_amdgcn_mfma_f32_16x16x32_bf16((b), (a), (c), 0, 0, 0)
 #define LDS16(ptr) (*(const LAS bf16x8*)(ptr))
+typedef short v4i16_t __attribute__((ext_vector_type(4)));
+__device__ __forceinline__ bf16x8 tr_frag(const LAS bf16_t* p, int pitch) {
+    const v4i16_t lo = __builtin_amdgcn_ds_read_tr16_b64_v4i16((LAS v4i16_t*)p), hi = __builtin_amdgcn_ds_read_tr16_b64_v4i16((LAS v4i16_t*)(p + 4 * pitch));
+    return (bf16x8){lo[0], lo[1], lo[2], lo[3], hi[0], hi[1], hi[2], hi[3]};
+}
 
 __device__ __forceinline__ void attn_phase(const Params& p, LAS unsigned char* lds, int G) {
     const int tid = threadIdx.x, lane = tid & 63, wave = tid >> 6, fr = lane & 15, fq = lane >> 4;
     const bf16_t* proj = (const bf16_t*)(p.ws + WS_HID); bf16_t* mix = (bf16_t*)(p.ws + WS_ACTB);
     LAS bf16_t* Kl = (LAS bf16_t*)lds;
-    LAS bf16_t* Vt = (LAS bf16_t*)(lds + 18432);
+    LAS bf16_t* Vl = (LAS bf16_t*)(lds + 18432);
     LAS bf16_t* Pl = (LAS bf16_t*)(lds + 36864 + wave * 9216);
     LAS float* stat = (LAS float*)(lds + 110592);
     const int h = wave, kvh = h >> 2;
     const float sink = p.in[8][h];
-    for (int unit = blockIdx.x; unit < T / 64; unit += G) {
-        const int row0 = unit * 64;
-        int sstart, send; if (row0 < TP) { sstart = row0 & ~8191; send = sstart + 8192; } else { sstart = TP + ((row0 - TP) & ~2047); send = sstart + 2048; }
+    const int skey = tid >> 3, sdch = tid & 7;
+    const int trb = (8 * fq + (fr >> 2)) * 72 + 4 * (fr & 3);
+    u32x4 pk[2], pv[2];
+#define ATT_RANGE(r0, lo, hi) do { int ss_, se_; if ((r0) < TP) { ss_ = (r0) & ~8191; se_ = ss_ + 8192; } else { ss_ = TP + (((r0) - TP) & ~2047); se_ = ss_ + 2048; } \
+        lo = ((r0) - 128 < ss_) ? ((ss_ - ((r0) - 128)) >> 6) : 0; hi = ((r0) + 128 >= se_) ? (((se_ - 64) - ((r0) - 128)) >> 6) : 4; } while (0)
+#define ATT_ISSUE(r0, kb) do { const bf16_t* src_ = proj + (size_t)((r0) - 128 + 64 * (kb) + skey) * DIN + 512 + sdch * 8; \
+        pk[0] = *(const u32x4*)src_; pv[0] = *(const u32x4*)(src_ + 128); pk[1] = *(const u32x4*)(src_ + 64); pv[1] = *(const u32x4*)(src_ + 192); } while (0)
+    int unit = blockIdx.x;
+    if (unit < T / 64) { int lo, hi; ATT_RANGE(unit * 64, lo, hi); ATT_ISSUE(unit * 64, lo); (void)hi; }
+    for (; unit < T / 64; unit += G) {
+        const int row0 = unit * 64; int kb_lo, kb_hi; ATT_RANGE(row0, kb_lo, kb_hi);
         bf16x8 qf[4][2];
 #pragma unroll
         for (int m = 0; m < 4; ++m)
@@ -362,43 +451,42 @@
         for (int m = 0; m < 4; ++m) { mrow[m] = sink; lrow[m] = 1.f;
 #pragma unroll
             for (int n = 0; n < 4; ++n) o[m][n] = (f32x4){0.f, 0.f, 0.f, 0.f}; }
-        for (int kb = 0; kb < 5; ++kb) {
+        for (int kb = kb_lo; kb <= kb_hi; ++kb) {
             const int kstart = row0 - 128 + 64 * kb;
-            if (kstart < sstart || kstart >= send) continue;
             __syncthreads();
 #pragma unroll
             for (int i = 0; i < 2; ++i) {
-                const int id = tid + NTHR * i, kv = id >> 9, key = (id >> 3) & 63, dch = id & 7;
-                const bf16_t* src = proj + (size_t)(kstart + key) * DIN + 512 + kv * 64 + dch * 8;
-                const u32x4 kq = *(const u32x4*)src, vq = *(const u32x4*)(src + 128);
-                *(LAS u32x4*)(Kl + (kv * 64 + key) * 72 + dch * 8) = kq;
-                LAS bf16_t* vd = Vt + (kv * 64 + dch * 8) * 72 + key;
-                vd[0 * 72] = (bf16_t)(vq.x & 0xffffu); vd[1 * 72] = (bf16_t)(vq.x >> 16); vd[2 * 72] = (bf16_t)(vq.y & 0xffffu); vd[3 * 72] = (bf16_t)(vq.y >> 16);
-                vd[4 * 72] = (bf16_t)(vq.z & 0xffffu); vd[5 * 72] = (bf16_t)(vq.z >> 16); vd[6 * 72] = (bf16_t)(vq.w & 0xffffu); vd[7 * 72] = (bf16_t)(vq.w >> 16);
+                *(LAS u32x4*)(Kl + (i * 64 + skey) * 72 + sdch * 8) = pk[i]; *(LAS u32x4*)(Vl + (i * 64 + skey) * 72 + sdch * 8) = pv[i];
             }
             __syncthreads();
-            f32x4 s[4][4];
-#pragma unroll
-            for (int n = 0; n < 4; ++n) {
-                const bf16x8 b0 = LDS16(Kl + (kvh * 64 + 16 * n + fr) * 72 + 8 * fq), b1 = LDS16(Kl + (kvh * 64 + 16 * n + fr) * 72 + 32 + 8 * fq);
-#pragma unroll
-                for (int m = 0; m < 4; ++m) { f32x4 a = (f32x4){0.f, 0.f, 0.f, 0.f}; a = MMA16(b0, qf[m][0], a); a = MMA16(b1, qf[m][1], a); s[m][n] = a; }
-            }
+            if (kb < kb_hi) { ATT_ISSUE(row0, kb + 1); }
+            else if (unit + G < T / 64) { int lo2, hi2; ATT_RANGE((unit + G) * 64, lo2, hi2); ATT_ISSUE((unit + G) * 64, lo2); (void)hi2; }
+            bf16x8 kf[4][2];
+#pragma unroll
+            for (int n = 0; n < 4; ++n) { kf[n][0] = LDS16(Kl + (kvh * 64 + 16 * n + fr) * 72 + 8 * fq); kf[n][1] = LDS16(Kl + (kvh * 64 + 16 * n + fr) * 72 + 32 + 8 * fq); }
+            const bool edge = (kb == 0) || (kb == 4);
 #pragma unroll
             for (int m = 0; m < 4; ++m) {
+                f32x4 s[4];
+#pragma unroll
+                for (int n = 0; n < 4; ++n) { f32x4 a = (f32x4){0.f, 0.f, 0.f, 0.f}; a = MMA16(kf[n][0], qf[m][0], a); a = MMA16(kf[n][1], qf[m][1], a); s[n] = a; }
                 const int i = row0 + 16 * m + fr; float mx = mrow[m];
-#pragma unroll
-                for (int n = 0; n < 4; ++n)
-#pragma unroll
-                    for (int e = 0; e < 4; ++e) { const int j = kstart + 16 * n + 4 * fq + e, dlt = i - j; const bool valid = (dlt <= 128) && (dlt >= -128); const float sv = valid ? s[m][n][e] : -1e30f; s[m][n][e] = sv; mx = fmaxf(mx, sv); }
+                if (edge) {
+#pragma unroll
+                    for (int n = 0; n < 4; ++n)
+#pragma unroll
+                        for (int e = 0; e < 4; ++e) { const int j = kstart + 16 * n + 4 * fq + e, dlt = i - j; const bool valid = (dlt <= 128) && (dlt >= -128); s[n][e] = valid ? s[n][e] : -1e30f; }
+                }
+#pragma unroll
+                for (int n = 0; n < 4; ++n) mx = fmaxf(fmaxf(mx, fmaxf(s[n][0], s[n][1])), fmaxf(s[n][2], s[n][3]));
                 mx = fmaxf(mx, __shfl_xor(mx, 16)); mx = fmaxf(mx, __shfl_xor(mx, 32));
-                const float alpha = fexp(mrow[m] - mx); mrow[m] = mx; float ps = 0.f;
+                const float alpha = fexp(mrow[m] - mx); mrow[m] = mx; float ps = 0.f; const float mxl = mx * 1.4426950408889634f;
 #pragma unroll
                 for (int n = 0; n < 4; ++n) {
-                    f32x4 pv;
-#pragma unroll
-                    for (int e = 0; e < 4; ++e) { pv[e] = fexp(s[m][n][e] - mx); ps += pv[e]; }
-                    u32x2 w; w.x = cvt_pk_bf16(pv[0], pv[1]); w.y = cvt_pk_bf16(pv[2], pv[3]);
+                    f32x4 pvv;
+#pragma unroll
+                    for (int e = 0; e < 4; ++e) { pvv[e] = __builtin_amdgcn_exp2f(s[n][e] * 1.4426950408889634f - mxl); ps += pvv[e]; }
+                    u32x2 w; w.x = cvt_pk_bf16(pvv[0], pvv[1]); w.y = cvt_pk_bf16(pvv[2], pvv[3]);
                     *(LAS u32x2*)(Pl + (16 * m + fr) * 72 + 16 * n + 4 * fq) = w;
                     o[m][n] = o[m][n] * alpha;
                 }
@@ -406,12 +494,19 @@
                 lrow[m] = lrow[m] * alpha + ps;
             }
             asm volatile("s_waitcnt lgkmcnt(0)" ::: "memory");
-#pragma unroll
-            for (int n = 0; n < 4; ++n) {
-                const bf16x8 b0 = LDS16(Vt + (kvh * 64 + 16 * n + fr) * 72 + 8 * fq), b1 = LDS16(Vt + (kvh * 64 + 16 * n + fr) * 72 + 32 + 8 * fq);
-#pragma unroll
-                for (int m = 0; m < 4; ++m) { const bf16x8 a0 = LDS16(Pl + (16 * m + fr) * 72 + 8 * fq), a1 = LDS16(Pl + (16 * m + fr) * 72 + 32 + 8 * fq);
-                    o[m][n] = MMA16(b0, a0, o[m][n]); o[m][n] = MMA16(b1, a1, o[m][n]); }
+            {
+#pragma unroll
+                for (int k = 0; k < 2; ++k) {
+                    bf16x8 pa[4], vb[4];
+#pragma unroll
+                    for (int m = 0; m < 4; ++m) pa[m] = LDS16(Pl + (16 * m + fr) * 72 + 32 * k + 8 * fq);
+#pragma unroll
+                    for (int n = 0; n < 4; ++n) vb[n] = tr_frag(Vl + (kvh * 64 + 32 * k) * 72 + trb + 16 * n, 72);
+#pragma unroll
+                    for (int n = 0; n < 4; ++n)
+#pragma unroll
+                        for (int m = 0; m < 4; ++m) o[m][n] = MMA16(vb[n], pa[m], o[m][n]);
+                }
             }
         }
 #pragma unroll
@@ -429,34 +524,39 @@
 #pragma unroll
             for (int n = 0; n < 4; ++n) { const f32x4 v = o[m][n] * rn; u32x2 w; w.x = cvt_pk_bf16(v[0], v[1]); w.y = cvt_pk_bf16(v[2], v[3]);
                 *(u32x2*)(mix + (size_t)(row0 + 16 * m + fr) * D + h * 64 + 16 * n + 4 * fq) = w; } }
-        __syncthreads();
-    }
+    }
+#undef ATT_RANGE
+#undef ATT_ISSUE
+    __syncthreads();
 }
 
 __device__ __forceinline__ void ret_kv_phase(const Params& p, LAS unsigned char* lds, int G) {
     const int tid = threadIdx.x, lane = tid & 63, wave = tid >> 6, fr = lane & 15, fq = lane >> 4;
-    const bf16_t* proj = (const bf16_t*)(p.ws + WS_HID); bf16_t* kvbuf = (bf16_t*)(p.ws + WS_ACTA);
-    LAS bf16_t* Vt = (LAS bf16_t*)lds; LAS bf16_t* Ktf = (LAS bf16_t*)(lds + 34816); LAS bf16_t* Ktb = (LAS bf16_t*)(lds + 69632);
-    for (int unit = blockIdx.x; unit < (T / 128) * 4; unit += G) {
-        const int c = unit >> 2, h = unit & 3, row0 = c * 128;
+    const bf16_t* proj = (const bf16_t*)(p.ws + WS_HID); bf16_t* kvbuf = (bf16_t*)p.out;
+    LAS bf16_t* Vl = (LAS bf16_t*)lds; LAS bf16_t* Kf = (LAS bf16_t*)(lds + 34816); LAS bf16_t* Kb = (LAS bf16_t*)(lds + 69632);
+    const int stok = tid >> 4, sdch = tid & 15;
+    const int trb = (8 * fq + (fr >> 2)) * 136 + 4 * (fr & 3);
+    u32x4 pk[4], pv[4];
+#define R1_ISSUE(u_) do { const bf16_t* src_ = proj + (size_t)(((u_) >> 2) * 128 + stok) * DIN + 1280 + ((u_) & 3) * 128 + sdch * 8; \
+        _Pragma("unroll") for (int i_ = 0; i_ < 4; ++i_) { pk[i_] = *(const u32x4*)(src_ + (size_t)i_ * 32 * DIN); pv[i_] = *(const u32x4*)(src_ + 512 + (size_t)i_ * 32 * DIN); } } while (0)
+    int unit = blockIdx.x;
+    if (unit < (T / 128) * 4) R1_ISSUE(unit);
+    for (; unit < (T / 128) * 4; unit += G) {
+        const int c = unit >> 2, h = unit & 3;
         const float ldf = p.in[10][h], ldb = p.in[11][h];
         __syncthreads();
 #pragma unroll
         for (int i = 0; i < 4; ++i) {
-            const int id = tid + NTHR * i, tok = id >> 4, dch = id & 15;
-            const bf16_t* src = proj + (size_t)(row0 + tok) * DIN + 1280 + h * 128 + dch * 8;
-            const u32x4 kq = *(const u32x4*)src, vq = *(const u32x4*)(src + 512);
-            const float wf = fexp(ldf * (float)(127 - tok)), wb = fexp(ldb * (float)tok);
-            const unsigned kw[4] = {kq.x, kq.y, kq.z, kq.w}, vw[4] = {vq.x, vq.y, vq.z, vq.w};
-#pragma unroll
-            for (int jj = 0; jj < 8; ++jj) {
-                const unsigned short kb16 = (unsigned short)((jj & 1) ? (kw[jj >> 1] >> 16) : (kw[jj >> 1] & 0xffffu)), vb16 = (unsigned short)((jj & 1) ? (vw[jj >> 1] >> 16) : (vw[jj >> 1] & 0xffffu));
-                const float kf = bf2f(kb16); const int o = (dch * 8 + jj) * 136 + tok;
-                Vt[o] = vb16; Ktf[o] = (bf16_t)f2bf(kf * wf); Ktb[o] = (bf16_t)f2bf(kf * wb);
-            }
+            const int tok = stok + 32 * i; const float wf = fexp(ldf * (float)(127 - tok)), wb = fexp(ldb * (float)tok);
+            const unsigned kw[4] = {pk[i].x, pk[i].y, pk[i].z, pk[i].w}; u32x4 of, ob; unsigned fo[4], bo[4];
+#pragma unroll
+            for (int q = 0; q < 4; ++q) { const float k0 = bf2f((unsigned short)(kw[q] & 0xffffu)), k1 = bf2f((unsigned short)(kw[q] >> 16)); fo[q] = cvt_pk_bf16(k0 * wf, k1 * wf); bo[q] = cvt_pk_bf16(k0 * wb, k1 * wb); }
+            of.x = fo[0]; of.y = fo[1]; of.z = fo[2]; of.w = fo[3]; ob.x = bo[0]; ob.y = bo[1]; ob.z = bo[2]; ob.w = bo[3];
+            *(LAS u32x4*)(Vl + tok * 136 + sdch * 8) = pv[i]; *(LAS u32x4*)(Kf + tok * 136 + sdch * 8) = of; *(LAS u32x4*)(Kb + tok * 136 + sdch * 8) = ob;
         }
         __syncthreads();
-        const int dir = wave >> 2, mt0 = (wave & 3) * 2; LAS bf16_t* Kt = dir ? Ktb : Ktf;
+        if (unit + G < (T / 128) * 4) R1_ISSUE(unit + G);
+        const int dir = wave >> 2, mt0 = (wave & 3) * 2; LAS bf16_t* Kx = dir ? Kb : Kf;
         f32x4 acc[2][8];
 #pragma unroll
         for (int mi = 0; mi < 2; ++mi)
@@ -464,9 +564,12 @@
             for (int n = 0; n < 8; ++n) acc[mi][n] = (f32x4){0.f, 0.f, 0.f, 0.f};
 #pragma unroll
         for (int k = 0; k < 4; ++k) {
-            const bf16x8 a0 = LDS16(Vt + ((mt0 + 0) * 16 + fr) * 136 + 32 * k + 8 * fq), a1 = LDS16(Vt + ((mt0 + 1) * 16 + fr) * 136 + 32 * k + 8 * fq);
-#pragma unroll
-            for (int n = 0; n < 8; ++n) { const bf16x8 b = LDS16(Kt + (16 * n + fr) * 136 + 32 * k + 8 * fq); acc[0][n] = MMA16(b, a0, acc[0][n]); acc[1][n] = MMA16(b, a1, acc[1][n]); }
+            const bf16x8 a0 = tr_frag(Vl + 32 * k * 136 + trb + (mt0 + 0) * 16, 136), a1 = tr_frag(Vl + 32 * k * 136 + trb + (mt0 + 1) * 16, 136);
+            bf16x8 bf[8];
+#pragma unroll
+            for (int n = 0; n < 8; ++n) bf[n] = tr_frag(Kx + 32 * k * 136 + trb + 16 * n, 136);
+#pragma unroll
+            for (int n = 0; n < 8; ++n) { acc[0][n] = MMA16(bf[n], a0, acc[0][n]); acc[1][n] = MMA16(bf[n], a1, acc[1][n]); }
         }
         bf16_t* dst = kvbuf + ((size_t)(c * 4 + h) * 2 + dir) * 16384;
 #pragma unroll
@@ -475,35 +578,39 @@
             for (int n = 0; n < 8; ++n) { u32x2 w; w.x = cvt_pk_bf16(acc[mi][n][0], acc[mi][n][1]); w.y = cvt_pk_bf16(acc[mi][n][2], acc[mi][n][3]);
                 *(u32x2*)(dst + ((mt0 + mi) * 16 + fr) * 128 + 16 * n + 4 * fq) = w; }
     }
+#undef R1_ISSUE
 }
 
 __device__ __forceinline__ void ret_scan_phase(const Params& p, int G) {
-    bf16_t* kvbuf = (bf16_t*)(p.ws + WS_ACTA);
+    bf16_t* kvbuf = (bf16_t*)p.out;
     const int nthr = G * NTHR;
     for (int t = blockIdx.x * NTHR + threadIdx.x; t < 131072; t += nthr) {
         {
             const int e4 = t & 4095, sdh = t >> 12, dir = sdh & 1, h = (sdh >> 1) & 3, b = sdh >> 3, c0 = 64 * b;
             const float Dk = fexp((dir ? p.in[11][h] : p.in[10][h]) * 128.0f);
             float st[4] = {0.f, 0.f, 0.f, 0.f};
-#pragma unroll 8
-            for (int step = 0; step < 64; ++step) {
-                const int c = dir ? (c0 + 63 - step) : (c0 + step);
-                u32x2* ptr = (u32x2*)(kvbuf + ((size_t)(c * 4 + h) * 2 + dir) * 16384 + e4 * 4);
-                const u32x2 v = *ptr; u32x2 w; w.x = pk2(st[0], st[1]); w.y = pk2(st[2], st[3]); *ptr = w;
-                st[0] = st[0] * Dk + bf2f((unsigned short)(v.x & 0xffffu)); st[1] = st[1] * Dk + bf2f((unsigned short)(v.x >> 16));
-                st[2] = st[2] * Dk + bf2f((unsigned short)(v.y & 0xffffu)); st[3] = st[3] * Dk + bf2f((unsigned short)(v.y >> 16));
+            for (int sb = 0; sb < 64; sb += 16) {
+                u32x2 v[16];
+#pragma unroll
+                for (int i = 0; i < 16; ++i) { const int c = dir ? (c0 + 63 - sb - i) : (c0 + sb + i); v[i] = *(const u32x2*)(kvbuf + ((size_t)(c * 4 + h) * 2 + dir) * 16384 + e4 * 4); }
+#pragma unroll
+                for (int i = 0; i < 16; ++i) { const int c = dir ? (c0 + 63 - sb - i) : (c0 + sb + i);
+                    u32x2 w; w.x = pk2(st[0], st[1]); w.y = pk2(st[2], st[3]); *(u32x2*)(kvbuf + ((size_t)(c * 4 + h) * 2 + dir) * 16384 + e4 * 4) = w;
+                    st[0] = st[0] * Dk + bf2f((unsigned short)(v[i].x & 0xffffu)); st[1] = st[1] * Dk + bf2f((unsigned short)(v[i].x >> 16));
+                    st[2] = st[2] * Dk + bf2f((unsigned short)(v[i].y & 0xffffu)); st[3] = st[3] * Dk + bf2f((unsigned short)(v[i].y >> 16)); }
             }
         }
         {
             const int e8 = t & 2047, sdh = t >> 11, dir = sdh & 1, h = (sdh >> 1) & 3, b = sdh >> 3, c0 = 256 + 16 * b;
             const float Dk = fexp((dir ? p.in[11][h] : p.in[10][h]) * 128.0f);
             float st[8] = {0.f, 0.f, 0.f, 0.f, 0.f, 0.f, 0.f, 0.f};
-#pragma unroll 4
-            for (int step = 0; step < 16; ++step) {
-                const int c = dir ? (c0 + 15 - step) : (c0 + step);
-                u32x4* ptr = (u32x4*)(kvbuf + ((size_t)(c * 4 + h) * 2 + dir) * 16384 + e8 * 8);
-                const u32x4 v = *ptr; u32x4 w; w.x = pk2(st[0], st[1]); w.y = pk2(st[2], st[3]); w.z = pk2(st[4], st[5]); w.w = pk2(st[6], st[7]); *ptr = w;
-                const unsigned vv[4] = {v.x, v.y, v.z, v.w};
+            u32x4 v[16];
+#pragma unroll
+            for (int i = 0; i < 16; ++i) { const int c = dir ? (c0 + 15 - i) : (c0 + i); v[i] = *(const u32x4*)(kvbuf + ((size_t)(c * 4 + h) * 2 + dir) * 16384 + e8 * 8); }
+#pragma unroll
+            for (int i = 0; i < 16; ++i) { const int c = dir ? (c0 + 15 - i) : (c0 + i);
+                u32x4 w; w.x = pk2(st[0], st[1]); w.y = pk2(st[2], st[3]); w.z = pk2(st[4], st[5]); w.w = pk2(st[6], st[7]); *(u32x4*)(kvbuf + ((size_t)(c * 4 + h) * 2 + dir) * 16384 + e8 * 8) = w;
+                const unsigned vv[4] = {v[i].x, v[i].y, v[i].z, v[i].w};
 #pragma unroll
                 for (int q = 0; q < 4; ++q) { st[2 * q] = st[2 * q] * Dk + bf2f((unsigned short)(vv[q] & 0xffffu)); st[2 * q + 1] = st[2 * q + 1] * Dk + bf2f((unsigned short)(vv[q] >> 16)); }
             }
@@ -513,24 +620,32 @@
 
 __device__ __forceinline__ void ret_out_phase(const Params& p, LAS unsigned char* lds, int G) {
     const int tid = threadIdx.x, lane = tid & 63, wave = tid >> 6, fr = lane & 15, fq = lane >> 4;
-    const bf16_t* proj = (const bf16_t*)(p.ws + WS_HID); const bf16_t* kvbuf = (const bf16_t*)(p.ws + WS_ACTA); bf16_t* mix = (bf16_t*)(p.ws + WS_ACTB);
-    LAS bf16_t* Ql = (LAS bf16_t*)lds; LAS bf16_t* Kl = (LAS bf16_t*)(lds + 34816); LAS bf16_t* Vt = (LAS bf16_t*)(lds + 69632); LAS bf16_t* Pl = (LAS bf16_t*)(lds + 104448);
-    for (int unit = blockIdx.x; unit < (T / 128) * 4; unit += G) {
+    const bf16_t* proj = (const bf16_t*)(p.ws + WS_HID); const bf16_t* kvbuf = (const bf16_t*)p.out; bf16_t* mix = (bf16_t*)(p.ws + WS_ACTB);
+    LAS bf16_t* Ql = (LAS bf16_t*)lds; LAS bf16_t* Kl = (LAS bf16_t*)(lds + 34816); LAS bf16_t* Vl = (LAS bf16_t*)(lds + 69632); LAS bf16_t* Pl = (LAS bf16_t*)(lds + 104448);
+    const int stok = tid >> 4, sdch = tid & 15;
+    const int trb = (8 * fq + (fr >> 2)) * 136 + 4 * (fr & 3);
+    const int il = 16 * wave + fr;
+    u32x4 pq[4], pk[4], pv[4];
+#define R3_ISSUE(u_) do { const bf16_t* src_ = proj + (size_t)(((u_) >> 2) * 128 + stok) * DIN + 768 + ((u_) & 3) * 128 + sdch * 8; \
+        _Pragma("unroll") for (int i_ = 0; i_ < 4; ++i_) { pq[i_] = *(const u32x4*)(src_ + (size_t)i_ * 32 * DIN); pk[i_] = *(const u32x4*)(src_ + 512 + (size_t)i_ * 32 * DIN); pv[i_] = *(const u32x4*)(src_ + 1024 + (size_t)i_ * 32 * DIN); } } while (0)
+    int unit = blockIdx.x;
+    if (unit < (T / 128) * 4) R3_ISSUE(unit);
+    for (; unit < (T / 128) * 4; unit += G) {
         const int c = unit >> 2, h = unit & 3, row0 = c * 128;
         const float ldf = p.in[10][h], ldb = p.in[11][h];
         __syncthreads();
 #pragma unroll
         for (int i = 0; i < 4; ++i) {
-            const int id = tid + NTHR * i, tok = id >> 4, dch = id & 15;
-            const bf16_t* src = proj + (size_t)(row0 + tok) * DIN + 768 + h * 128 + dch * 8;
-            const u32x4 qq = *(const u32x4*)src, kq = *(const u32x4*)(src + 512), vq = *(const u32x4*)(src + 1024);
-            *(LAS u32x4*)(Ql + tok * 136 + dch * 8) = qq; *(LAS u32x4*)(Kl + tok * 136 + dch * 8) = kq;
-            LAS bf16_t* vd = Vt + (dch * 8) * 136 + tok;
-            vd[0 * 136] = (bf16_t)(vq.x & 0xffffu); vd[1 * 136] = (bf16_t)(vq.x >> 16); vd[2 * 136] = (bf16_t)(vq.y & 0xffffu); vd[3 * 136] = (bf16_t)(vq.y >> 16);
-            vd[4 * 136] = (bf16_t)(vq.z & 0xffffu); vd[5 * 136] = (bf16_t)(vq.z >> 16); vd[6 * 136] = (bf16_t)(vq.w & 0xffffu); vd[7 * 136] = (bf16_t)(vq.w >> 16);
+            const int tok = stok + 32 * i;
+            *(LAS u32x4*)(Ql + tok * 136 + sdch * 8) = pq[i]; *(LAS u32x4*)(Kl + tok * 136 + sdch * 8) = pk[i]; *(LAS u32x4*)(Vl + tok * 136 + sdch * 8) = pv[i];
         }
         __syncthreads();
-        const int il = 16 * wave + fr;
+        u32x4 sfr[4], sbr[4];
+        {
+            const bf16_t* sf = kvbuf + ((size_t)(c * 4 + h) * 2) * 16384 + stok * 128 + sdch * 8;
+#pragma unroll
+            for (int i = 0; i < 4; ++i) { sfr[i] = *(const u32x4*)(sf + i * 32 * 128); sbr[i] = *(const u32x4*)(sf + 16384 + i * 32 * 128); }
+        }
         bf16x8 qa[4];
 #pragma unroll
         for (int k = 0; k < 4; ++k) qa[k] = LDS16(Ql + il * 136 + 32 * k + 8 * fq);
@@ -538,40 +653,69 @@
         {
             f32x4 s[8];
 #pragma unroll
-            for (int n = 0; n < 8; ++n) { s[n] = (f32x4){0.f, 0.f, 0.f, 0.f};
-#pragma unroll
-                for (int k = 0; k < 4; ++k) s[n] = MMA16(LDS16(Kl + (16 * n + fr) * 136 + 32 * k + 8 * fq), qa[k], s[n]); }
-#pragma unroll
-            for (int n = 0; n < 8; ++n) { f32x4 pv;
-#pragma unroll
-                for (int e = 0; e < 4; ++e) { const int j = 16 * n + 4 * fq + e, dlt = il - j; const float mk = dlt > 0 ? fexp(ldf * (float)dlt) : (dlt < 0 ? fexp(ldb * (float)(-dlt)) : 2.0f); pv[e] = s[n][e] * mk; }
-                u32x2 w; w.x = cvt_pk_bf16(pv[0], pv[1]); w.y = cvt_pk_bf16(pv[2], pv[3]);
+            for (int n = 0; n < 8; ++n) s[n] = (f32x4){0.f, 0.f, 0.f, 0.f};
+#pragma unroll
+            for (int k = 0; k < 4; ++k) {
+#pragma unroll
+                for (int nh = 0; nh < 2; ++nh) { bf16x8 bf[4];
+#pragma unroll
+                    for (int n = 0; n < 4; ++n) bf[n] = LDS16(Kl + (16 * (4 * nh + n) + fr) * 136 + 32 * k + 8 * fq);
+#pragma unroll
+                    for (int n = 0; n < 4; ++n) s[4 * nh + n] = MMA16(bf[n], qa[k], s[4 * nh + n]); }
+            }
+#pragma unroll
+            for (int n = 0; n < 8; ++n) { f32x4 pvv;
+#pragma unroll
+                for (int e = 0; e < 4; ++e) { const int j = 16 * n + 4 * fq + e, dlt = il - j; const float mk = dlt > 0 ? fexp(ldf * (float)dlt) : (dlt < 0 ? fexp(ldb * (float)(-dlt)) : 2.0f); pvv[e] = s[n][e] * mk; }
+                u32x2 w; w.x = cvt_pk_bf16(pvv[0], pvv[1]); w.y = cvt_pk_bf16(pvv[2], pvv[3]);
                 *(LAS u32x2*)(Pl + il * 136 + 16 * n + 4 * fq) = w; }
             asm volatile("s_waitcnt lgkmcnt(0)" ::: "memory");
             bf16x8 pa[4];
 #pragma unroll
             for (int k = 0; k < 4; ++k) pa[k] = LDS16(Pl + il * 136 + 32 * k + 8 * fq);
 #pragma unroll
-            for (int n = 0; n < 8; ++n) { o1[n] = (f32x4){0.f, 0.f, 0.f, 0.f};
-#pragma unroll
-                for (int k = 0; k < 4; ++k) o1[n] = MMA16(LDS16(Vt + (16 * n + fr) * 136 + 32 * k + 8 * fq), pa[k], o1[n]); }
+            for (int n = 0; n < 8; ++n) o1[n] = (f32x4){0.f, 0.f, 0.f, 0.f};
+#pragma unroll
+            for (int k = 0; k < 4; ++k) {
+#pragma unroll
+                for (int nh = 0; nh < 2; ++nh) { bf16x8 bf[4];
+#pragma unroll
+                    for (int n = 0; n < 4; ++n) bf[n] = tr_frag(Vl + 32 * k * 136 + trb + 16 * (4 * nh + n), 136);
+#pragma unroll
+                    for (int n = 0; n < 4; ++n) o1[4 * nh + n] = MMA16(bf[n], pa[k], o1[4 * nh + n]); }
+            }
         }
         __syncthreads();
-        {
-            const bf16_t* sf = kvbuf + ((size_t)(c * 4 + h) * 2) * 16384;
-#pragma unroll
-            for (int i = 0; i < 4; ++i) { const int id = tid + NTHR * i, dv = id >> 4, dch = id & 15;
-                *(LAS u32x4*)(Kl + dv * 136 + dch * 8) = *(const u32x4*)(sf + dv * 128 + dch * 8);
-                *(LAS u32x4*)(Pl + dv * 136 + dch * 8) = *(const u32x4*)(sf + 16384 + dv * 128 + dch * 8); }
-        }
+#pragma unroll
+        for (int i = 0; i < 4; ++i) { const int dv = stok + 32 * i; *(LAS u32x4*)(Kl + dv * 136 + sdch * 8) = sfr[i]; *(LAS u32x4*)(Pl + dv * 136 + sdch * 8) = sbr[i]; }
         __syncthreads();
+        if (unit + G < (T / 128) * 4) R3_ISSUE(unit + G);
+        u32x2 gv[8];
+        { const bf16_t* gsrc = proj + (size_t)(row0 + il) * DIN + 2304 + h * 128 + 4 * fq;
+#pragma unroll
+            for (int n = 0; n < 8; ++n) gv[n] = *(const u32x2*)(gsrc + 16 * n); }
         {
             const float ef = fexp(ldf * (float)(il + 1)), eb = fexp(ldb * (float)(128 - il));
 #pragma unroll
-            for (int n = 0; n < 8; ++n) { f32x4 a = (f32x4){0.f, 0.f, 0.f, 0.f}, b = (f32x4){0.f, 0.f, 0.f, 0.f};
-#pragma unroll
-                for (int k = 0; k < 4; ++k) { a = MMA16(LDS16(Kl + (16 * n + fr) * 136 + 32 * k + 8 * fq), qa[k], a); b = MMA16(LDS16(Pl + (16 * n + fr) * 136 + 32 * k + 8 * fq), qa[k], b); }
-                o1[n] = o1[n] + a * ef + b * eb; }
+            for (int pass = 0; pass < 2; ++pass) {
+                const LAS bf16_t* St = pass ? Pl : Kl; const float ew = pass ? eb : ef;
+#pragma unroll
+                for (int nh = 0; nh < 2; ++nh) {
+                    f32x4 a[4];
+#pragma unroll
+                    for (int n = 0; n < 4; ++n) a[n] = (f32x4){0.f, 0.f, 0.f, 0.f};
+#pragma unroll
+                    for (int k = 0; k < 4; ++k) {
+                        bf16x8 bf[4];
+#pragma unroll
+                        for (int n = 0; n < 4; ++n) bf[n] = LDS16(St + (16 * (4 * nh + n) + fr) * 136 + 32 * k + 8 * fq);
+#pragma unroll
+                        for (int n = 0; n < 4; ++n) a[n] = MMA16(bf[n], qa[k], a[n]);
+                    }
+#pragma unroll
+                    for (int n = 0; n < 4; ++n) o1[4 * nh + n] = o1[4 * nh + n] + a[n] * ew;
+                }
+            }
         }
         float sm = 0.f;
 #pragma unroll
@@ -582,14 +726,14 @@
         for (int n = 0; n < 8; ++n) { o1[n] = o1[n] - mu; sq += (o1[n][0] * o1[n][0] + o1[n][1] * o1[n][1]) + (o1[n][2] * o1[n][2] + o1[n][3] * o1[n][3]); }
         sq += __shfl_xor(sq, 16); sq += __shfl_xor(sq, 32);
         const float rs = __builtin_amdgcn_rsqf(sq * (1.0f / 128.0f) + EPS);
-        const bf16_t* gsrc = proj + (size_t)(row0 + il) * DIN + 2304 + h * 128 + 4 * fq;
         bf16_t* dst = mix + (size_t)(row0 + il) * D + 512 + h * 128 + 4 * fq;
 #pragma unroll
-        for (int n = 0; n < 8; ++n) { const u32x2 g = *(const u32x2*)(gsrc + 16 * n);
+        for (int n = 0; n < 8; ++n) { const u32x2 g = gv[n];
             const float g0 = bf2f((unsigned short)(g.x & 0xffffu)), g1 = bf2f((unsigned short)(g.x >> 16)), g2 = bf2f((unsigned short)(g.y & 0xffffu)), g3 = bf2f((unsigned short)(g.y >> 16));
             u32x2 w; w.x = cvt_pk_bf16(silu_f(g0) * o1[n][0] * rs, silu_f(g1) * o1[n][1] * rs); w.y = cvt_pk_bf16(silu_f(g2) * o1[n][2] * rs, silu_f(g3) * o1[n][3] * rs);
             *(u32x2*)(dst + 16 * n) = w; }
     }
+#undef R3_ISSUE
 }
 
 __device__ __forceinline__ void final_norm_phase(const Params& p, int G) {
@@ -604,6 +748,95 @@
         for (int j = 0; j < 4; ++j) xr[64 * j] = v[j] * rstd * gp[64 * j];
     }
 }
+
+#define XB_TMO      128
+#define XB_XCNT(j)  (256  + 64 * (j))
+#define XB_XSUB(j)  (1280 + 64 * (j))
+#define XB_XGEN(j)  (2304 + 64 * (j))
+#define XB_TOP      3328
+#define XB_TOPGEN   3392
+#define XCD_BAR_WORDS 3456
+#define XB_SPIN_CAP (1u << 18)
+
+__device__ __forceinline__ unsigned xb_ld(unsigned* p)              { return __hip_atomic_load(p, __ATOMIC_RELAXED, __HIP_MEMORY_SCOPE_AGENT); }
+__device__ __forceinline__ unsigned xb_add(unsigned* p, unsigned v) { return __hip_atomic_fetch_add(p, v, __ATOMIC_RELAXED, __HIP_MEMORY_SCOPE_AGENT); }
+__device__ __forceinline__ unsigned xb_xcc_id() { return (unsigned)__builtin_amdgcn_s_getreg((3 << 11) | 20) & 0xFu; }
+#define XB_SPIN(cond, bar) do { unsigned _sp = 0; while (cond) { __builtin_amdgcn_s_sleep(1); \
+    if ((++_sp & 255u) == 0u) { if (xb_ld(&(bar)[XB_TMO])) break; if (_sp > XB_SPIN_CAP) { atomicAdd(&(bar)[XB_TMO], 1u); break; } } } } while (0)
+
+struct XcdBarrier {
+    unsigned* bar; unsigned x;
+    volatile LAS unsigned* st;
+};
+
+__device__ __forceinline__ XcdBarrier xcd_barrier_post(unsigned* bar, volatile LAS unsigned* st) {
+    XcdBarrier b; b.bar = bar; b.x = xb_xcc_id(); b.st = st;
+    if (threadIdx.x == 0) (void)xb_add(&bar[XB_XCNT(b.x)], 1u);
+    return b;
+}
+__device__ __forceinline__ void xcd_barrier_complete(unsigned* bar, unsigned x, unsigned& nloc, unsigned& nx) {
+    const unsigned G = gridDim.x * gridDim.y * gridDim.z;
+    unsigned sum, cnt, mine, sp = 0u;
+    for (;;) {
+        sum = 0u; cnt = 0u; mine = 0u;
+#pragma unroll
+        for (unsigned j = 0; j < 16; ++j) { const unsigned c = xb_ld(&bar[XB_XCNT(j)]); sum += c; cnt += (c > 0u) ? 1u : 0u; mine = (j == x) ? c : mine; }
+        if (sum == G) break;
+        __builtin_amdgcn_s_sleep(1);
+        if ((++sp & 255u) == 0u) { if (xb_ld(&bar[XB_TMO])) break; if (sp > XB_SPIN_CAP) { atomicAdd(&bar[XB_TMO], 1u); break; } }
+    }
+    nloc = mine > 0u ? mine : 1u; nx = cnt > 0u ? cnt : 1u;
+}
+
+__device__ __forceinline__ void xcd_barrier(const XcdBarrier& b) {
+    asm volatile("s_waitcnt vmcnt(0)" ::: "memory");
+    __syncthreads();
+    if (threadIdx.x == 0) {
+        unsigned* bar = b.bar;
+        __builtin_amdgcn_s_waitcnt(0);
+        unsigned nloc = b.st[0], nx = b.st[1];
+        if (nloc == 0u) { xcd_barrier_complete(bar, b.x, nloc, nx); b.st[0] = nloc; b.st[1] = nx; }
+        const unsigned old = xb_add(&bar[XB_XSUB(b.x)], 1u);
+        const unsigned gen = old / nloc;
+        if (old + 1u == (gen + 1u) * nloc) {
+            __builtin_amdgcn_fence(__ATOMIC_RELEASE, "agent");
+            asm volatile("s_waitcnt vmcnt(0)" ::: "memory");
+            const unsigned og = xb_add(&bar[XB_TOP], 1u);
+            const unsigned tg = og / nx;
+            if (og + 1u == (tg + 1u) * nx) xb_add(&bar[XB_TOPGEN], 1u);
+            else XB_SPIN(xb_ld(&bar[XB_TOPGEN]) == tg, bar);
+            __builtin_amdgcn_fence(__ATOMIC_ACQUIRE, "agent");
+            xb_add(&bar[XB_XGEN(b.x)], 1u);
+            asm volatile("s_waitcnt vmcnt(0)" ::: "memory");
+        } else {
+            XB_SPIN(xb_ld(&bar[XB_XGEN(b.x)]) == gen, bar);
+            __builtin_amdgcn_fence(__ATOMIC_ACQUIRE, "agent");
+            asm volatile("s_waitcnt vmcnt(0)" ::: "memory");
+        }
+    }
+    __syncthreads();
+}
+
+struct ChainOrder : pg8::StaticOrder {
+    const unsigned* ready; unsigned need; unsigned* donew;
+    __device__ __forceinline__ void a_ready(const pg8::Unit& u) const {
+        if (ready) {
+            if (threadIdx.x < 64) {
+                unsigned spins = 0;
+                while ((unsigned)__builtin_amdgcn_readfirstlane(__hip_atomic_load(ready + 64 * u.pm, __ATOMIC_RELAXED, __HIP_MEMORY_SCOPE_AGENT)) < need) { if (++spins > (1u << 22)) break; __builtin_amdgcn_s_sleep(2); }
+                asm volatile("s_waitcnt vmcnt(0)" ::: "memory");
+            }
+            asm volatile("" ::: "memory"); __builtin_amdgcn_s_barrier(); asm volatile("" ::: "memory");
+        }
+    }
+    mutable int pend;
+    __device__ __forceinline__ void done(const pg8::Unit& u) const {
+        if (donew) { if (pend >= 0 && (threadIdx.x & 63) == 0) __hip_atomic_fetch_add(donew + 64 * pend, 1u, __ATOMIC_RELAXED, __HIP_MEMORY_SCOPE_AGENT); pend = u.pm; }
+    }
+    __device__ __forceinline__ void flush() const {
+        if (donew && pend >= 0) { asm volatile("s_waitcnt vmcnt(0)" ::: "memory"); if ((threadIdx.x & 63) == 0) __hip_atomic_fetch_add(donew + 64 * pend, 1u, __ATOMIC_RELAXED, __HIP_MEMORY_SCOPE_AGENT); pend = -1; }
+    }
+};
 
 constexpr int NPHASE = 11;
 __global__ void __launch_bounds__(NTHR, 2) mk_fwd(Params p) {
@@ -612,55 +845,73 @@
     const int G = gridDim.x, lo = p.ph_lo, hi = p.ph_hi;
     cg::grid_group grid = cg::this_grid();
 #define IN(k) (lo <= (k) && (k) < hi)
-#define SEAM(k) do { if (IN(k) && IN((k) + 1)) grid.sync(); } while (0)
+    volatile LAS unsigned* bst = (volatile LAS unsigned*)(lds + 147392);
+    if (threadIdx.x == 0) { bst[0] = 0u; bst[1] = 0u; }
+    __syncthreads();
+    XcdBarrier xbar = xcd_barrier_post((unsigned*)(p.ws + WS_TABR) + 192 * 64, bst);
+    unsigned* rankw = (unsigned*)(p.ws + WS_TABR) + 192 * 64 + 3584;
+    if (threadIdx.x == 0) { const unsigned x = xb_xcc_id() & 7u; const unsigned r = __hip_atomic_fetch_add(rankw + 8 * x, 1u, __ATOMIC_RELAXED, __HIP_MEMORY_SCOPE_AGENT); bst[2] = r * 8u + x; }
+    if (p.ph_lo < -1000) grid.sync();
+#define SEAM(k) do { if (IN(k) && IN((k) + 1)) xcd_barrier(xbar); } while (0)
     bf16_t* ACTA = (bf16_t*)(p.ws + WS_ACTA); bf16_t* ACTB = (bf16_t*)(p.ws + WS_ACTB); bf16_t* HID = (bf16_t*)(p.ws + WS_HID);
     float* SSQ = (float*)(p.ws + WS_SSQ);
-    if (IN(0)) { p0_prologue(p, lds, G); }
+    if (IN(0)) { p0_prologue(p, lds, G); if (DUP & 1) { __syncthreads(); p0_prologue(p, lds, G); } }
     SEAM(0);
+    int vc = (int)blockIdx.x; bool chain_ok = false;
+    if (IN(0) && IN(1) && G == 256) {
+        if (threadIdx.x == 0) { unsigned ok = 1u; for (int j = 0; j < 8; ++j) ok &= (__hip_atomic_load(rankw + 8 * j, __ATOMIC_RELAXED, __HIP_MEMORY_SCOPE_AGENT) == 32u) ? 1u : 0u; bst[3] = ok; }
+        __syncthreads();
+        if (bst[3]) { vc = (int)bst[2]; chain_ok = (MK_CHAIN != 0); }
+    }
+    unsigned* rdy = (unsigned*)(p.ws + WS_TABR) + 192 * 64 + 4096;
+#define RDY(k) (rdy + (k) * 12288)
+#define CHAIN_SEAM(k) do { if (chain_ok) { __builtin_amdgcn_fence(__ATOMIC_ACQUIRE, "agent"); asm volatile("s_waitcnt vmcnt(0)" ::: "memory"); __syncthreads(); } else SEAM(k); } while (0)
     if (IN(1)) {
-        pg8::Gemm g{ACTA, (const bf16_t*)(p.ws + WS_WGU1), T, 2 * FF, D}; pg8::StaticOrder S; S.init(T, 2 * FF, G, (int)blockIdx.x);
+        pg8::Gemm g{ACTA, (const bf16_t*)(p.ws + WS_WGU1), T, 2 * FF, D}; ChainOrder S; S.init(T, 2 * FF, G, vc); S.ready = nullptr; S.need = 0u; S.donew = chain_ok ? RDY(0) : nullptr; S.pend = -1;
         EpiSwiGLU<false> E{HID, nullptr};
-        pg8::gemm_phase<EpiSwiGLU<false>, pg8::StaticOrder, PG8_ALIGN, PG8_SP2>(lds, g, S, E);
-    }
-    SEAM(1);
+        pg8::gemm_phase<EpiSwiGLU<false>, ChainOrder, PG8_ALIGN, PG8_SP2>(lds, g, S, E); S.flush();
+    }
+    CHAIN_SEAM(1);
     if (IN(2)) {
-        pg8::Gemm g{HID, (const bf16_t*)(p.ws + WS_WD1), T, D, FF}; pg8::StaticOrder S; S.init(T, D, G, (int)blockIdx.x);
-        EpiResid<true, true> E{p.in[0], p.in[1] - (size_t)TP * D, p.out, ACTA, SSQ, 0.5f};
-        pg8::gemm_phase<EpiResid<true, true>, pg8::StaticOrder, PG8_ALIGN, PG8_SP2>(lds, g, S, E);
-    }
-    SEAM(2);
+        pg8::Gemm g{HID, (const bf16_t*)(p.ws + WS_WD1), T, D, FF}; ChainOrder S; S.init(T, D, G, vc); S.ready = chain_ok ? RDY(0) : nullptr; S.need = 176u; S.donew = chain_ok ? RDY(1) : nullptr; S.pend = -1;
+        EpiResid<false, false, true, true> E{p.in[0], p.in[1] - (size_t)TP * D, nullptr, nullptr, ACTA, SSQ, 0.5f};
+        pg8::gemm_phase<EpiResid<false, false, true, true>, ChainOrder, PG8_ALIGN, PG8_SP2>(lds, g, S, E); S.flush();
+    }
+    CHAIN_SEAM(2);
     if (IN(3)) {
-        pg8::Gemm g{ACTA, (const bf16_t*)(p.ws + WS_WIN), T, DIN, D}; pg8::StaticOrder S; S.init(T, DIN, G, (int)blockIdx.x);
-        EpiProj E{HID, SSQ, (const float*)(p.ws + WS_TABA), (const float*)(p.ws + WS_TABR)};
-        pg8::gemm_phase<EpiProj, pg8::StaticOrder, PG8_ALIGN, PG8_SP2>(lds, g, S, E);
+        pg8::Gemm g{ACTA, (const bf16_t*)(p.ws + WS_WIN), T, DIN, D}; ChainOrder S; S.init(T, DIN, G, vc); S.ready = chain_ok ? RDY(1) : nullptr; S.need = 32u; S.donew = nullptr; S.pend = -1;
+        EpiProj E{HID, SSQ};
+        pg8::gemm_phase<EpiProj, ChainOrder, PG8_ALIGN, PG8_SP2>(lds, g, S, E);
     }
     SEAM(3);
-    if (IN(4)) { attn_phase(p, lds, G); ret_kv_phase(p, lds, G); }
+    if (IN(4)) { attn_phase(p, lds, G); ret_kv_phase(p, lds, G); if (DUP & 2) { attn_phase(p, lds, G); } if (DUP & 4) { ret_kv_phase(p, lds, G); } }
     SEAM(4);
     if (IN(5)) { ret_scan_phase(p, G); }
     SEAM(5);
-    if (IN(6)) { ret_out_phase(p, lds, G); }
+    if (IN(6)) { ret_out_phase(p, lds, G); if (DUP & 8) { ret_out_phase(p, lds, G); } }
     SEAM(6);
     if (IN(7)) {
         __syncthreads();
-        pg8::Gemm g{ACTB, (const bf16_t*)(p.ws + WS_WOUT), T, D, D}; pg8::StaticOrder S; S.init(T, D, G, (int)blockIdx.x);
-        EpiResid<true, true> E{p.out, p.out, p.out, ACTA, SSQ, 1.0f};
-        pg8::gemm_phase<EpiResid<true, true>, pg8::StaticOrder, PG8_ALIGN, PG8_SP2>(lds, g, S, E);
-    }
-    SEAM(7);
+        pg8::Gemm g{ACTB, (const bf16_t*)(p.ws + WS_WOUT), T, D, D}; ChainOrder S; S.init(T, D, G, vc); S.ready = nullptr; S.need = 0u; S.donew = chain_ok ? RDY(2) : nullptr; S.pend = -1;
+        EpiResid<true, false, true, true> E{nullptr, nullptr, ACTA, nullptr, ACTA, SSQ, 1.0f};
+        pg8::gemm_phase<EpiResid<true, false, true, true>, ChainOrder, PG8_ALIGN, PG8_SP2>(lds, g, S, E); S.flush();
+    }
+    CHAIN_SEAM(7);
     if (IN(8)) {
-        pg8::Gemm g{ACTA, (const bf16_t*)(p.ws + WS_WGU2), T, 2 * FF, D}; pg8::StaticOrder S; S.init(T, 2 * FF, G, (int)blockIdx.x);
+        pg8::Gemm g{ACTA, (const bf16_t*)(p.ws + WS_WGU2), T, 2 * FF, D}; ChainOrder S; S.init(T, 2 * FF, G, vc); S.ready = chain_ok ? RDY(2) : nullptr; S.need = 32u; S.donew = chain_ok ? RDY(3) : nullptr; S.pend = -1;
         EpiSwiGLU<true> E{HID, SSQ};
-        pg8::gemm_phase<EpiSwiGLU<true>, pg8::StaticOrder, PG8_ALIGN, PG8_SP2>(lds, g, S, E);
-    }
-    SEAM(8);
+        pg8::gemm_phase<EpiSwiGLU<true>, ChainOrder, PG8_ALIGN, PG8_SP2>(lds, g, S, E); S.flush();
+    }
+    CHAIN_SEAM(8);
+    const bool fused_final = (G == 256) && IN(10);
     if (IN(9)) {
-        pg8::Gemm g{HID, (const bf16_t*)(p.ws + WS_WD2), T, D, FF}; pg8::StaticOrder S; S.init(T, D, G, (int)blockIdx.x);
-        EpiResid<false, false> E{p.out, p.out, p.out, nullptr, nullptr, 0.5f};
-        pg8::gemm_phase<EpiResid<false, false>, pg8::StaticOrder, PG8_ALIGN, PG8_SP2>(lds, g, S, E);
-    }
-    SEAM(9);
-    if (IN(10)) { final_norm_phase(p, G); }
+        pg8::Gemm g{HID, (const bf16_t*)(p.ws + WS_WD2), T, D, FF}; ChainOrder S; S.init(T, D, G, vc); S.ready = chain_ok ? RDY(3) : nullptr; S.need = 176u; S.donew = nullptr; S.pend = -1;
+        if (fused_final) { EpiFinal E{ACTA, p.out, SSQ, (unsigned*)(p.ws + WS_TABR), p.in[17]};
+            pg8::gemm_phase<EpiFinal, ChainOrder, PG8_ALIGN, PG8_SP2>(lds, g, S, E); }
+        else { EpiResid<true, true, false, false> E{nullptr, nullptr, ACTA, p.out, nullptr, nullptr, 0.5f};
+            pg8::gemm_phase<EpiResid<true, true, false, false>, ChainOrder, PG8_ALIGN, PG8_SP2>(lds, g, S, E); }
+    }
+    if (!fused_final) { SEAM(9); if (IN(10)) { final_norm_phase(p, G); } }
 #undef IN
 #undef SEAM
 }
@@ -677,6 +928,7 @@
         grid = cus;
     }
     if (grid < 0) return;
+    if (hipMemsetAsync((unsigned char*)d_ws + WS_TABR, 0, (192 * 64 + 4096 + 4 * 12288) * 4, stream) != hipSuccess) { fprintf(stderr, "kernel_launch: memset of the control words failed\n"); return; }
     Params a{};
     for (int i = 0; i < 18; ++i) a.in[i] = (const float*)d_in[i];
     a.out = (float*)d_out; a.ws = (unsigned char*)d_ws;
```
